# Kernel optimization log

Hardware: AMD Instinct MI355X
Metric: run time of the kernel (lower is better)

## Reference

```python
"""Hybrid diffusion / flow-matching backbone: DEPTH layers of a parallel-branch token-mixing block (short gated conv | bidirectional RWKV-7 time mixing | 2-D neighbourhood attention) merged by per-channel sigmoid gates, followed by a SwiGLU FFN. Both sub-layers use sandwich RMSNorm and adaLN shift/scale/gate modulation. Context tokens form an un-noised prefix processed by the same weights.

Inputs:  x (BATCH, SEQ, D_MODEL) latent tokens, c (BATCH, D_MODEL) conditioning vector,
         ctx (BATCH, CTX_LEN, D_MODEL) context tokens, c_ctx (D_MODEL,) learned context modulation vector,
         plus per-layer parameters stacked on a leading DEPTH axis.
Output:  (BATCH, SEQ, D_MODEL) latent stream after DEPTH layers.
"""
import jax, jax.numpy as jnp
from jax import lax

D_MODEL = 1024
BATCH = 8
SEQ = 8192
DEPTH = 2

GRID_W = 64
CTX_LEN = 256
N_BRANCH = 3
MIX_W = 512
HEAD_DIM = 64
N_HEADS = MIX_W // HEAD_DIM
CONV_WIDTH = 3
D_DECAY_LORA = 64
D_AAA_LORA = 64
D_GATE_LORA = 128
NA_ROWS = 8
NA_COLS = 16
D_FF = -(-(8 * D_MODEL) // (3 * 256)) * 256
ROPE_THETA = 10000.0
EPS = 1e-6
LN_X_EPS = 64e-5
NEG_INF = -1e30

C_CONV = 3 * MIX_W
C_RWKV = 3 * MIX_W + D_DECAY_LORA + D_AAA_LORA
C_ATTN = 3 * MIX_W
C_GATE = N_BRANCH * D_MODEL
D_IN = C_CONV + C_RWKV + D_GATE_LORA + C_ATTN + C_GATE
IN_SPLITS = [C_CONV, C_CONV + C_RWKV, C_CONV + C_RWKV + D_GATE_LORA, C_CONV + C_RWKV + D_GATE_LORA + C_ATTN]
RWKV_SPLITS = [MIX_W, 2 * MIX_W, 3 * MIX_W, 3 * MIX_W + D_DECAY_LORA]


def rms_norm(x, g):
    xf = x.astype(jnp.float32)
    y = xf * lax.rsqrt(jnp.mean(xf * xf, axis=-1, keepdims=True) + EPS)
    return (y * g.astype(jnp.float32)).astype(x.dtype)


def heads(t):
    return t.reshape(t.shape[:-1] + (N_HEADS, HEAD_DIM))


def shift_seq(z, offset):
    if offset == 1:
        return jnp.pad(z[:, :-1], ((0, 0), (1, 0), (0, 0)))
    return jnp.pad(z[:, 1:], ((0, 0), (0, 1), (0, 0)))


def short_conv_mixer(u, conv_w):
    b_gate, c_gate, h = jnp.split(u, 3, axis=-1)
    z = c_gate * h
    zc = conv_w[0] * shift_seq(z, 1) + conv_w[1] * z + conv_w[2] * shift_seq(z, -1)
    return b_gate * zc


def rwkv_scan_inputs(z, mu, w0, w2, a0, a2, k_k, k_a):
    f32 = jnp.float32
    per_dir = []
    for d, offset in enumerate((1, -1)):
        zd = z + mu[d] * (shift_seq(z, offset) - z)
        r, k, v, lw, la = jnp.split(zd, RWKV_SPLITS, axis=-1)
        w_log = -jax.nn.softplus(-(w0[d] + jnp.tanh(lw) @ w2[d])) - 0.5
        decay = jnp.exp(-jnp.exp(w_log.astype(f32)))
        a = jax.nn.sigmoid(a0[d] + la @ a2[d])
        kk = heads(k * k_k).astype(f32)
        kk = kk * lax.rsqrt(jnp.maximum(jnp.sum(kk * kk, axis=-1, keepdims=True), 1e-24))
        k = k * (1.0 + (a - 1.0) * k_a)
        seqs = [heads(t).astype(f32) for t in (r, decay, k, v)] + [-kk, kk * heads(a).astype(f32)]
        if d == 1:
            seqs = [jnp.flip(t, axis=1) for t in seqs]
        per_dir.append(seqs)
    return [jnp.stack(pair, axis=0).transpose(2, 0, 1, 3, 4) for pair in zip(*per_dir)]


def wkv_scan(state0, xs, emit):
    def step(S, inp):
        r, w, k, v, a, b = inp
        sa = jnp.einsum('dbhij,dbhj->dbhi', S, a)
        S = S * w[..., None, :] + sa[..., :, None] * b[..., None, :] + v[..., :, None] * k[..., None, :]
        y = jnp.einsum('dbhij,dbhj->dbhi', S, r) if emit else None
        return S, y
    return lax.scan(step, state0, tuple(xs))


def merge_dirs(t):
    return t[:, 0] + jnp.flip(t[:, 1], axis=0)


def rwkv_readout(ys, xs, lg, r_k, g2, lnx_g, lnx_b):
    f32 = jnp.float32
    r, k, v = xs[0], xs[2], xs[3]
    y = merge_dirs(ys)
    bonus = merge_dirs(jnp.sum(r * k * r_k.astype(f32), axis=-1, keepdims=True) * v)
    mean = jnp.mean(y, axis=-1, keepdims=True)
    var = jnp.mean(jnp.square(y - mean), axis=-1, keepdims=True)
    y = (y - mean) * lax.rsqrt(var + LN_X_EPS) * heads(lnx_g).astype(f32) + heads(lnx_b).astype(f32) + bonus
    T, B = y.shape[0], y.shape[1]
    y = y.transpose(1, 0, 2, 3).reshape(B, T, MIX_W).astype(lg.dtype)
    return y * (jax.nn.sigmoid(lg) @ g2)


def axial_rope(x, row, col):
    def rotate(xp, pos):
        half = xp.shape[-1] // 2
        freqs = ROPE_THETA ** (-jnp.arange(half, dtype=jnp.float32) / half)
        ang = pos.astype(jnp.float32)[:, None] * freqs
        cos, sin = jnp.cos(ang)[None, :, None, :], jnp.sin(ang)[None, :, None, :]
        x1, x2 = jnp.split(xp.astype(jnp.float32), 2, axis=-1)
        return jnp.concatenate([x1 * cos - x2 * sin, x1 * sin + x2 * cos], axis=-1)
    rd = HEAD_DIM // 2
    return jnp.concatenate([rotate(x[..., :rd], row), rotate(x[..., rd:], col)], axis=-1).astype(x.dtype)


def neighbourhood_attention(q, k, v, k_ctx, v_ctx, rpb):
    f32 = jnp.float32
    B, T = q.shape[0], q.shape[1]
    rows = T // GRID_W
    kh = min(NA_ROWS, rows)
    band = kh * GRID_W
    scale = HEAD_DIM ** -0.5
    t = jnp.arange(T)
    q_rot = axial_rope(q, t // GRID_W, t % GRID_W).transpose(0, 2, 1, 3)
    k_rot = axial_rope(k, t // GRID_W, t % GRID_W).transpose(0, 2, 1, 3)
    q_pl = q.transpose(0, 2, 1, 3)
    v_l = v.transpose(0, 2, 1, 3)
    kc = k_ctx.transpose(0, 2, 1, 3)
    vc = v_ctx.transpose(0, 2, 1, 3)
    key_col = jnp.arange(band) % GRID_W
    q_col = jnp.arange(GRID_W)
    col_start = jnp.clip(q_col - NA_COLS // 2, 0, GRID_W - NA_COLS)
    in_win = (key_col[None, :] >= col_start[:, None]) & (key_col[None, :] < col_start[:, None] + NA_COLS)
    dc = jnp.clip(key_col[None, :] - q_col[:, None] + NA_COLS - 1, 0, 2 * NA_COLS - 2)

    def row_block(i):
        row_start = jnp.clip(i - kh // 2, 0, rows - kh)
        qi = lax.dynamic_slice_in_dim(q_rot, i * GRID_W, GRID_W, axis=2)
        qpi = lax.dynamic_slice_in_dim(q_pl, i * GRID_W, GRID_W, axis=2)
        kb = lax.dynamic_slice_in_dim(k_rot, row_start * GRID_W, band, axis=2)
        vb = lax.dynamic_slice_in_dim(v_l, row_start * GRID_W, band, axis=2)
        dr = jnp.broadcast_to(row_start + jnp.arange(band) // GRID_W - i + NA_ROWS - 1, (GRID_W, band))
        bias = rpb[:, dr, dc].astype(f32)
        s_lat = jnp.einsum('bhqd,bhkd->bhqk', qi, kb).astype(f32) * scale + bias
        s_lat = jnp.where(in_win, s_lat, NEG_INF)
        s_ctx = jnp.einsum('bhqd,bhkd->bhqk', qpi, kc).astype(f32) * scale
        p = jax.nn.softmax(jnp.concatenate([s_lat, s_ctx], axis=-1), axis=-1).astype(v.dtype)
        return (jnp.einsum('bhqk,bhkd->bhqd', p[..., :band], vb)
                + jnp.einsum('bhqk,bhkd->bhqd', p[..., band:], vc))

    out = lax.map(row_block, jnp.arange(rows))
    return out.transpose(1, 0, 3, 2, 4).reshape(B, T, MIX_W)


def context_attention(q, k, v):
    s = jnp.einsum('blhd,bmhd->bhlm', q, k).astype(jnp.float32) * HEAD_DIM ** -0.5
    p = jax.nn.softmax(s, axis=-1).astype(v.dtype)
    out = jnp.einsum('bhlm,bmhd->blhd', p, v)
    return out.reshape(out.shape[0], out.shape[1], MIX_W)


def merge_branches(gate_u, branches, w_up, w_o):
    gates = jax.nn.sigmoid(gate_u.reshape(gate_u.shape[:-1] + (N_BRANCH, D_MODEL)))
    proj = jnp.einsum('btnm,nmd->btnd', jnp.stack(branches, axis=-2), w_up)
    return jnp.sum(gates * proj, axis=-2) @ w_o


def swiglu(h, w_in, w_out):
    a, b = jnp.split(h @ w_in, 2, axis=-1)
    return (jax.nn.silu(a) * b) @ w_out


def token_mixing(hx, hc, w_in, conv_w, rwkv_mu, rwkv_w0, rwkv_w2, rwkv_a0, rwkv_a2, rwkv_kk, rwkv_ka,
                 rwkv_rk, rwkv_g2, lnx_g, lnx_b, na_rpb, w_up, w_o, with_ctx_out):
    conv_x, rz_x, lg_x, att_x, gate_x = jnp.split(hx @ w_in, IN_SPLITS, axis=-1)
    conv_c, rz_c, lg_c, att_c, gate_c = jnp.split(hc @ w_in, IN_SPLITS, axis=-1)
    a_x = short_conv_mixer(conv_x, conv_w)
    B = hx.shape[0]
    state0 = jnp.zeros((2, B, N_HEADS, HEAD_DIM, HEAD_DIM), jnp.float32)
    xs_c = rwkv_scan_inputs(rz_c, rwkv_mu, rwkv_w0, rwkv_w2, rwkv_a0, rwkv_a2, rwkv_kk, rwkv_ka)
    state_c, ys_c = wkv_scan(state0, xs_c, with_ctx_out)
    xs_x = rwkv_scan_inputs(rz_x, rwkv_mu, rwkv_w0, rwkv_w2, rwkv_a0, rwkv_a2, rwkv_kk, rwkv_ka)
    _, ys_x = wkv_scan(state_c, xs_x, True)
    b_x = rwkv_readout(ys_x, xs_x, lg_x, rwkv_rk, rwkv_g2, lnx_g, lnx_b)
    q_x, k_x, v_x = [heads(t) for t in jnp.split(att_x, 3, axis=-1)]
    q_c, k_c, v_c = [heads(t) for t in jnp.split(att_c, 3, axis=-1)]
    c_x = neighbourhood_attention(q_x, k_x, v_x, k_c, v_c, na_rpb)
    y_x = merge_branches(gate_x, (a_x, b_x, c_x), w_up, w_o)
    if not with_ctx_out:
        return y_x, None
    a_c = short_conv_mixer(conv_c, conv_w)
    b_c = rwkv_readout(ys_c, xs_c, lg_c, rwkv_rk, rwkv_g2, lnx_g, lnx_b)
    c_c = context_attention(q_c, k_c, v_c)
    y_c = merge_branches(gate_c, (a_c, b_c, c_c), w_up, w_o)
    return y_x, y_c


def setup_inputs(seed: int = 0) -> dict:
    key = jax.random.key(seed)
    ks = jax.random.split(key, 26)
    f32 = jnp.float32
    def nrm(k, shape, s):
        return s * jax.random.normal(k, shape, f32)
    return {
        'x': nrm(ks[0], (BATCH, SEQ, D_MODEL), 1.0),
        'c': nrm(ks[1], (BATCH, D_MODEL), 1.0),
        'ctx': nrm(ks[2], (BATCH, CTX_LEN, D_MODEL), 1.0),
        'c_ctx': nrm(ks[3], (D_MODEL,), 1.0),
        'w_ada': nrm(ks[4], (DEPTH, D_MODEL, 6 * D_MODEL), D_MODEL ** -0.5),
        'b_ada': nrm(ks[5], (DEPTH, 6 * D_MODEL), 0.01),
        'norm_g': 1.0 + nrm(ks[6], (DEPTH, 4, D_MODEL), 0.05),
        'w_in': nrm(ks[7], (DEPTH, D_MODEL, D_IN), D_MODEL ** -0.5),
        'conv_w': nrm(ks[8], (DEPTH, CONV_WIDTH, MIX_W), CONV_WIDTH ** -0.5),
        'rwkv_mu': jax.random.uniform(ks[9], (DEPTH, 2, C_RWKV), f32, 0.0, 1.0),
        'rwkv_w0': jax.random.uniform(ks[10], (DEPTH, 2, MIX_W), f32, -6.0, 0.0),
        'rwkv_w2': nrm(ks[11], (DEPTH, 2, D_DECAY_LORA, MIX_W), 0.1 * D_DECAY_LORA ** -0.5),
        'rwkv_a0': nrm(ks[12], (DEPTH, 2, MIX_W), 0.1),
        'rwkv_a2': nrm(ks[13], (DEPTH, 2, D_AAA_LORA, MIX_W), 0.5 * D_AAA_LORA ** -0.5),
        'rwkv_kk': 0.85 + nrm(ks[14], (DEPTH, MIX_W), 0.05),
        'rwkv_ka': 1.0 + nrm(ks[15], (DEPTH, MIX_W), 0.05),
        'rwkv_rk': nrm(ks[16], (DEPTH, N_HEADS, HEAD_DIM), 0.1),
        'rwkv_g2': nrm(ks[17], (DEPTH, D_GATE_LORA, MIX_W), D_GATE_LORA ** -0.5),
        'lnx_g': 1.0 + nrm(ks[18], (DEPTH, MIX_W), 0.05),
        'lnx_b': nrm(ks[19], (DEPTH, MIX_W), 0.01),
        'na_rpb': nrm(ks[20], (DEPTH, N_HEADS, 2 * NA_ROWS - 1, 2 * NA_COLS - 1), 0.1),
        'w_up': nrm(ks[21], (DEPTH, N_BRANCH, MIX_W, D_MODEL), MIX_W ** -0.5),
        'w_o': nrm(ks[22], (DEPTH, D_MODEL, D_MODEL), D_MODEL ** -0.5),
        'w_ffn_in': nrm(ks[23], (DEPTH, D_MODEL, 2 * D_FF), D_MODEL ** -0.5),
        'w_ffn_out': nrm(ks[24], (DEPTH, D_FF, D_MODEL), D_FF ** -0.5),
    }


def reference(x, c, ctx, c_ctx, w_ada, b_ada, norm_g, w_in, conv_w, rwkv_mu, rwkv_w0, rwkv_w2, rwkv_a0,
              rwkv_a2, rwkv_kk, rwkv_ka, rwkv_rk, rwkv_g2, lnx_g, lnx_b, na_rpb, w_up, w_o, w_ffn_in, w_ffn_out):
    for l in range(DEPTH):
        with_ctx_out = l < DEPTH - 1
        mod_x = (jax.nn.silu(c) @ w_ada[l] + b_ada[l])[:, None, :]
        mod_c = jax.nn.silu(c_ctx) @ w_ada[l] + b_ada[l]
        sh1, sc1, gate1, sh2, sc2, gate2 = jnp.split(mod_x, 6, axis=-1)
        csh1, csc1, cgate1, csh2, csc2, cgate2 = jnp.split(mod_c, 6, axis=-1)
        hx = rms_norm(x, norm_g[l, 0]) * (1.0 + sc1) + sh1
        hc = rms_norm(ctx, norm_g[l, 0]) * (1.0 + csc1) + csh1
        y_x, y_c = token_mixing(hx, hc, w_in[l], conv_w[l], rwkv_mu[l], rwkv_w0[l], rwkv_w2[l], rwkv_a0[l],
                                rwkv_a2[l], rwkv_kk[l], rwkv_ka[l], rwkv_rk[l], rwkv_g2[l], lnx_g[l], lnx_b[l],
                                na_rpb[l], w_up[l], w_o[l], with_ctx_out)
        x = x + gate1 * rms_norm(y_x, norm_g[l, 1])
        hx = rms_norm(x, norm_g[l, 2]) * (1.0 + sc2) + sh2
        x = x + gate2 * rms_norm(swiglu(hx, w_ffn_in[l], w_ffn_out[l]), norm_g[l, 3])
        if with_ctx_out:
            ctx = ctx + cgate1 * rms_norm(y_c, norm_g[l, 1])
            hc = rms_norm(ctx, norm_g[l, 2]) * (1.0 + csc2) + csh2
            ctx = ctx + cgate2 * rms_norm(swiglu(hc, w_ffn_in[l], w_ffn_out[l]), norm_g[l, 3])
    return x
```

## Files before the change

### kernel.hip

```cpp
#include <hip/hip_runtime.h>
#include <hip/hip_cooperative_groups.h>
#include <cstdio>
namespace cg = cooperative_groups;

#ifndef MULTI_LAUNCH
#define MULTI_LAUNCH 0
#endif

typedef unsigned short bf16_t;
typedef short bf16x8 __attribute__((ext_vector_type(8)));
typedef float f32x4 __attribute__((ext_vector_type(4)));

constexpr int NB = 8, SEQ = 8192, DM = 1024, CTXL = 256;
constexpr int TL = NB * SEQ, TC = NB * CTXL, TT = TL + TC;
constexpr int DIN = 7936, DFF = 2816, NPROJ = 4864, MIXW = 512;
constexpr int NLAYER = 2;

constexpr size_t SZ_BTIN = (size_t)DIN * 1024 * 2, SZ_BTUP = (size_t)3072 * 512 * 2, SZ_BTO3 = (size_t)1024 * 3072 * 2,
                 SZ_BTF1 = (size_t)5632 * 1024 * 2, SZ_BTF2 = (size_t)1024 * 2816 * 2, SZ_BTG2 = (size_t)512 * 256 * 2;
constexpr size_t OFF_BTIN = 0, OFF_BTUP = OFF_BTIN + SZ_BTIN, OFF_BTO3 = OFF_BTUP + SZ_BTUP, OFF_BTF1 = OFF_BTO3 + SZ_BTO3,
                 OFF_BTF2 = OFF_BTF1 + SZ_BTF1, OFF_BTG2 = OFF_BTF2 + SZ_BTF2, OFF_MISC = OFF_BTG2 + SZ_BTG2;
constexpr size_t OFF_MOD = OFF_MISC;
constexpr size_t OFF_ROPE = OFF_MOD + (size_t)2 * 9 * 6144 * 4;
constexpr size_t OFF_CTXRES = OFF_MISC + (1u << 20);
constexpr size_t OFF_HX = OFF_CTXRES + (size_t)TC * 1024 * 4;
constexpr size_t SZ_HX = (size_t)TT * 1024 * 2;
constexpr size_t SZ_SEG = (size_t)TT * 1536 * 2;
constexpr size_t OFF_SCONV = OFF_HX + SZ_HX, OFF_SATTN = OFF_SCONV + SZ_SEG, OFF_SRKV = OFF_SATTN + SZ_SEG, OFF_SLORA = OFF_SRKV + SZ_SEG;
constexpr size_t OFF_BR = OFF_SLORA + (size_t)TT * 256 * 2;
constexpr size_t SZ_BR1 = (size_t)TT * 512 * 2;
constexpr size_t WS_END = OFF_BR + 3 * SZ_BR1;
constexpr size_t OFF_BON = OFF_SCONV;
constexpr size_t OFF_VT = OFF_SCONV + 2 * SZ_BR1;
constexpr size_t OFF_VTC = OFF_VT + (size_t)TL * 512 * 2;
constexpr size_t OFF_Y = OFF_HX;
constexpr size_t OFF_G = OFF_SCONV;
constexpr size_t OFF_H = OFF_SCONV;
constexpr size_t OFF_HXB = OFF_SRKV;

constexpr int LDS_BYTES = 144 * 1024;

struct Params {
    const float* in[25];
    float* out;
    unsigned char* ws;
    int ph_lo, ph_hi;
};
enum { I_X = 0, I_C, I_CTX, I_CCTX, I_WADA, I_BADA, I_NORMG, I_WIN, I_CONVW, I_MU, I_W0, I_W2, I_A0, I_A2, I_KK, I_KA, I_RK, I_G2, I_LNXG, I_LNXB, I_RPB, I_WUP, I_WO, I_WF1, I_WF2 };

__device__ __forceinline__ float bf2f(unsigned v16) { return __uint_as_float(v16 << 16); }
__device__ __forceinline__ float bflo(unsigned u) { return __uint_as_float(u << 16); }
__device__ __forceinline__ float bfhi(unsigned u) { return __uint_as_float(u & 0xffff0000u); }
__device__ __forceinline__ unsigned cvtpk(float lo, float hi) { unsigned r; asm volatile("v_cvt_pk_bf16_f32 %0, %1, %2" : "=v"(r) : "v"(lo), "v"(hi)); return r; }
__device__ __forceinline__ bf16_t f2bf(float f) { return (bf16_t)(cvtpk(f, 0.f) & 0xffffu); }
template <int CTRL> __device__ __forceinline__ float dpp(float x) { return __builtin_bit_cast(float, __builtin_amdgcn_mov_dpp(__builtin_bit_cast(int, x), CTRL, 0xf, 0xf, true)); }
constexpr int XOR1 = 0xB1, XOR2 = 0x4E, XOR7 = 0x141, XOR8 = 0x128;
__device__ __forceinline__ float sum8(float x) { x += dpp<XOR1>(x); x += dpp<XOR2>(x); x += dpp<XOR7>(x); return x; }
__device__ __forceinline__ float sum16(float x) { x = sum8(x); x += dpp<XOR8>(x); return x; }
__device__ __forceinline__ float xrow16_max(float x) {
    auto s = __builtin_amdgcn_permlane16_swap(__float_as_uint(x), __float_as_uint(x), false, false);
    x = fmaxf(__uint_as_float(s[0]), __uint_as_float(s[1]));
    auto t = __builtin_amdgcn_permlane32_swap(__float_as_uint(x), __float_as_uint(x), false, false);
    return fmaxf(__uint_as_float(t[0]), __uint_as_float(t[1]));
}
__device__ __forceinline__ float xrow16_sum(float x) {
    auto s = __builtin_amdgcn_permlane16_swap(__float_as_uint(x), __float_as_uint(x), false, false);
    x = __uint_as_float(s[0]) + __uint_as_float(s[1]);
    auto t = __builtin_amdgcn_permlane32_swap(__float_as_uint(x), __float_as_uint(x), false, false);
    return __uint_as_float(t[0]) + __uint_as_float(t[1]);
}
__device__ __forceinline__ float wave_sum(float x) { return xrow16_sum(sum16(x)); }
template <class T> __device__ __forceinline__ T* lnd(T* q) { const unsigned long long v = (unsigned long long)q; unsigned lo = __builtin_amdgcn_readfirstlane((unsigned)v), hi = __builtin_amdgcn_readfirstlane((unsigned)(v >> 32)); asm volatile("" : "+s"(lo), "+s"(hi)); return (T*)(((unsigned long long)hi << 32) | lo); }
__device__ __forceinline__ int my_tid() { int t = threadIdx.x; asm volatile("" : "+v"(t)); return t; }
__device__ __forceinline__ int my_bid() { int t = __builtin_amdgcn_readfirstlane(blockIdx.x); asm volatile("" : "+s"(t)); return t; }
__device__ __forceinline__ int my_nb() { int t = __builtin_amdgcn_readfirstlane(gridDim.x); asm volatile("" : "+s"(t)); return t; }
__device__ __forceinline__ float sigmoidf_(float x) { return 1.f / (1.f + __expf(-x)); }
__device__ __forceinline__ float tanh_fast(float x) { return 1.f - 2.f / (1.f + __expf(2.f * x)); }

namespace pg8 {
#define PG8_LAS __attribute__((address_space(3)))
constexpr int BM = 256, BK = 64, HALF = 128, HTB = HALF * BK * 2, STAGE_BYTES = 8 * HTB, NXCD = 8, WGM = 8;
__host__ __device__ __forceinline__ int lds_byte(int r, int c) { const int st = (r >> 4) * 2 + (c >> 5), rr = r & 15, cc = c & 31, ob = rr * 64 + cc * 2; return st * 1024 + (ob ^ (((ob >> 9) & 1) << 5)); }
__host__ __device__ __forceinline__ void stage_rc(int b, int& R, int& C) { const int st = b / 1024, sb = b % 1024, swz = sb ^ (((sb >> 9) & 1) << 5); R = (st >> 1) * 16 + swz / 64; C = (st & 1) * 32 + (swz % 64) / 2; }
struct Unit { int pm, pn; };
struct Gemm { const bf16_t* A; const bf16_t* Bt; int M, N, K, lda; int a_div; size_t a_bstride; };
struct StaticOrder {
    int nM, nN, nwg, G, c;
    __host__ __device__ void init(int M, int N, int G_, int c_) { nM = M / BM; nN = N / BM; nwg = nM * nN; G = G_; c = c_; }
    __host__ __device__ bool next(int i, Unit& u) const {
        const long L = (long)i * G + c; if (L >= nwg) return false;
        int wgid = (int)L; { const int q = nwg / NXCD, r = nwg % NXCD, xcd = wgid % NXCD, off = wgid / NXCD; wgid = (xcd < r ? xcd * (q + 1) : r * (q + 1) + (xcd - r) * q) + off; }
        const int nig = WGM * nN, gid = wgid / nig, fm = gid * WGM, gsz = (nM - fm) < WGM ? (nM - fm) : WGM;
        u.pm = fm + ((wgid % nig) % gsz); u.pn = (wgid % nig) / gsz; return true;
    }
};

template <class Epi>
__device__ __forceinline__ void gemm_phase(PG8_LAS unsigned char* lds, const Gemm g, const StaticOrder& S, const Epi& E) {
    const int tid = my_tid(), wid = __builtin_amdgcn_readfirstlane(tid >> 6), lane = tid & 63, wr = wid >> 2, wc = wid & 3, fr = lane & 15, fq = lane >> 4;
    const int K = g.K, nt = K / BK, lda = g.lda;
    unsigned voffA[2], voffB[2];
#pragma unroll
    for (int i = 0; i < 2; ++i) { int R, C; stage_rc(tid * 16 + i * 8192, R, C);
        voffA[i] = (unsigned)(R * lda + C) * 2u; voffB[i] = (unsigned)(R * K + C) * 2u; }
    const size_t kstep = (size_t)(BK * 2);
    const size_t hsA = (size_t)HALF * lda * 2, hsB = (size_t)HALF * K * 2;
    const size_t tsA = 2 * hsA, tsB = 2 * hsB;
    const unsigned ldsw = (unsigned)wid * 1024u;
    const int aoff = lds_byte(wr * 64 + fr, fq * 8), boff = lds_byte(wc * 32 + fr, fq * 8);
#define PG8_SA(b, h) (((b) * 2 + (h)) * HTB)
#define PG8_SB(b, h) ((4 + (b) * 2 + (h)) * HTB)
#define PG8_STAGE(bufoff, gbase, voff) do { _Pragma("unroll") for (int _i = 0; _i < 2; ++_i) \
        __builtin_amdgcn_global_load_lds((const unsigned*)((const char*)(gbase) + (voff)[_i]), (PG8_LAS unsigned*)(lds + (bufoff) + ldsw + _i * 8192), 16, 0, 0); } while (0)
#define PG8_LDA(dst, b, h) do { _Pragma("unroll") for (int m = 0; m < 4; ++m) _Pragma("unroll") for (int k = 0; k < 2; ++k) dst[m][k] = *(const PG8_LAS bf16x8*)(lds + PG8_SA(b, h) + aoff + m * 2048 + k * 1024); } while (0)
#define PG8_LDB(dst, b, h) do { _Pragma("unroll") for (int n = 0; n < 2; ++n) _Pragma("unroll") for (int k = 0; k < 2; ++k) dst[n][k] = *(const PG8_LAS bf16x8*)(lds + PG8_SB(b, h) + boff + n * 2048 + k * 1024); } while (0)
#define PG8_MMA(ai, bj, At, Bt) do { __builtin_amdgcn_s_setprio(1); _Pragma("unroll") for (int m = 0; m < 4; ++m) _Pragma("unroll") for (int n = 0; n < 2; ++n) _Pragma("unroll") for (int k = 0; k < 2; ++k) \
        acc[ai][bj][m][n] = __builtin_amdgcn_mfma_f32_16x16x32_bf16(Bt[n][k], At[m][k], acc[ai][bj][m][n], 0, 0, 0); __builtin_amdgcn_s_setprio(0); } while (0)
#define PG8_WAIT_V(n) asm volatile("s_waitcnt vmcnt(" #n ")" ::: "memory")
#define PG8_WAIT_L(n) asm volatile("s_waitcnt lgkmcnt(" #n ")" ::: "memory")
#define PG8_BAR __builtin_amdgcn_s_barrier()
#define PG8_SCHED __builtin_amdgcn_sched_barrier(0)
#define PG8_APTR(u) ((const char*)g.A + (size_t)((u).pn / g.a_div) * g.a_bstride + (size_t)(u).pm * tsA)
    Unit cur, nxt; int ui = 0;
    if (!S.next(0, cur)) return;
    f32x4 acc[2][2][4][2];
#pragma unroll
    for (int a = 0; a < 2; ++a)
#pragma unroll
        for (int b = 0; b < 2; ++b)
#pragma unroll
            for (int m = 0; m < 4; ++m)
#pragma unroll
                for (int n = 0; n < 2; ++n) acc[a][b][m][n] = (f32x4){0.f, 0.f, 0.f, 0.f};
    bf16x8 At[4][2], B0[2][2], B1[2][2];
    const char* cA = PG8_APTR(cur); const char* cB = (const char*)g.Bt + (size_t)cur.pn * tsB;
    PG8_STAGE(PG8_SB(0, 0), cB, voffB); PG8_STAGE(PG8_SA(0, 0), cA, voffA); PG8_STAGE(PG8_SB(0, 1), cB + hsB, voffB); PG8_STAGE(PG8_SA(0, 1), cA + hsA, voffA);
    if (wr == 1) PG8_BAR;
    PG8_WAIT_V(4); PG8_BAR;
    PG8_STAGE(PG8_SB(1, 0), cB + kstep, voffB); PG8_STAGE(PG8_SA(1, 0), cA + kstep, voffA); PG8_STAGE(PG8_SB(1, 1), cB + hsB + kstep, voffB);
    PG8_WAIT_V(6); PG8_BAR;
    for (;;) {
        const bool has_next = S.next(ui + 1, nxt);
        const char* nA = has_next ? PG8_APTR(nxt) : cA; const char* nB = has_next ? (const char*)g.Bt + (size_t)nxt.pn * tsB : cB;
        for (int t = 0; t < nt; t += 2) {
            const bool last = (t == nt - 2);
            const char* a1 = cA + (size_t)(t + 1) * kstep;
            const char* a2 = last ? nA : cA + (size_t)(t + 2) * kstep; const char* b2 = last ? nB : cB + (size_t)(t + 2) * kstep;
            const char* a3 = a2 + kstep; const char* b3 = b2 + kstep;
            PG8_LDB(B0, 0, 0); PG8_SCHED; PG8_LDA(At, 0, 0); PG8_STAGE(PG8_SA(1, 1), a1 + hsA, voffA);
            PG8_WAIT_L(8); PG8_BAR; PG8_WAIT_L(0); PG8_MMA(0, 0, At, B0); PG8_BAR; PG8_SCHED;
            PG8_LDB(B1, 0, 1); PG8_STAGE(PG8_SB(0, 0), b2, voffB);
            PG8_BAR; PG8_WAIT_L(0); PG8_MMA(0, 1, At, B1); PG8_BAR;
            PG8_LDA(At, 0, 1); PG8_STAGE(PG8_SA(0, 0), a2, voffA);
            PG8_BAR; PG8_WAIT_L(0); PG8_MMA(1, 0, At, B0); PG8_BAR; PG8_SCHED;
            PG8_STAGE(PG8_SB(0, 1), b2 + hsB, voffB);
            PG8_WAIT_V(6); PG8_BAR; PG8_MMA(1, 1, At, B1); PG8_BAR;
            PG8_LDB(B0, 1, 0); PG8_SCHED; PG8_LDA(At, 1, 0); PG8_STAGE(PG8_SA(0, 1), a2 + hsA, voffA);
            PG8_WAIT_L(8); PG8_BAR; PG8_WAIT_L(0); PG8_MMA(0, 0, At, B0); PG8_BAR; PG8_SCHED;
            PG8_LDB(B1, 1, 1); PG8_STAGE(PG8_SB(1, 0), b3, voffB);
            PG8_BAR; PG8_WAIT_L(0); PG8_MMA(0, 1, At, B1); PG8_BAR;
            PG8_LDA(At, 1, 1); PG8_STAGE(PG8_SA(1, 0), a3, voffA);
            PG8_BAR; PG8_WAIT_L(0); PG8_MMA(1, 0, At, B0); PG8_BAR; PG8_SCHED;
            PG8_STAGE(PG8_SB(1, 1), b3 + hsB, voffB);
            PG8_WAIT_V(6); PG8_BAR; PG8_MMA(1, 1, At, B1); PG8_BAR;
        }
        E(acc, cur, wr, wc, fr, fq);
        if (!has_next) break;
#pragma unroll
        for (int a = 0; a < 2; ++a)
#pragma unroll
            for (int b = 0; b < 2; ++b)
#pragma unroll
                for (int m = 0; m < 4; ++m)
#pragma unroll
                    for (int n = 0; n < 2; ++n) acc[a][b][m][n] = (f32x4){0.f, 0.f, 0.f, 0.f};
        cur = nxt; cA = nA; cB = nB; ++ui;
    }
    PG8_WAIT_V(0);
    if (wr == 0) PG8_BAR;
    PG8_BAR;
#undef PG8_SA
#undef PG8_SB
#undef PG8_STAGE
#undef PG8_LDA
#undef PG8_LDB
#undef PG8_MMA
#undef PG8_WAIT_V
#undef PG8_WAIT_L
#undef PG8_BAR
#undef PG8_SCHED
#undef PG8_APTR
}

template <class F> struct EpiT {
    F f;
    __device__ __forceinline__ void operator()(const f32x4 (&acc)[2][2][4][2], const Unit& u, int wr, int wc, int fr, int fq) const {
        const int row0 = u.pm * BM + wr * 64 + fr;
#pragma unroll
        for (int ai = 0; ai < 2; ++ai)
#pragma unroll
            for (int m = 0; m < 4; ++m) {
                const int row = row0 + ai * HALF + m * 16;
#pragma unroll
                for (int bj = 0; bj < 2; ++bj) f(row, u.pn, bj * HALF + wc * 32 + fq * 4, acc[ai][bj][m][0], acc[ai][bj][m][1]);
            }
    }
};
}


__device__ __forceinline__ void st4bf(bf16_t* p, f32x4 v) { *(uint2*)p = make_uint2(cvtpk(v[0], v[1]), cvtpk(v[2], v[3])); }

struct FProj {
    unsigned char* ws;
    __device__ __forceinline__ void operator()(int row, int pn, int cw, f32x4 v0, f32x4 v1) const {
        bf16_t* p;
        if (pn < 18) { const int seg = pn / 6; p = (bf16_t*)(ws + OFF_SCONV + (size_t)seg * SZ_SEG) + (size_t)row * 1536 + (pn - seg * 6) * 256 + cw; }
        else p = (bf16_t*)(ws + OFF_SLORA) + (size_t)row * 256 + cw;
        st4bf(p, v0); st4bf(p + 16, v1);
    }
};
struct FPlain { bf16_t* O; int ld;
    __device__ __forceinline__ void operator()(int row, int pn, int cw, f32x4 v0, f32x4 v1) const {
        bf16_t* p = O + (size_t)row * ld + pn * 256 + cw; st4bf(p, v0); st4bf(p + 16, v1); } };
struct FSig { bf16_t* O; int ld;
    __device__ __forceinline__ void operator()(int row, int pn, int cw, f32x4 v0, f32x4 v1) const {
        bf16_t* p = O + (size_t)row * ld + pn * 256 + cw;
#pragma unroll
        for (int j = 0; j < 4; ++j) { v0[j] = sigmoidf_(v0[j]); v1[j] = sigmoidf_(v1[j]); }
        st4bf(p, v0); st4bf(p + 16, v1); } };
struct FMulG { bf16_t* G; int ld;
    __device__ __forceinline__ void operator()(int row, int pn, int cw, f32x4 v0, f32x4 v1) const {
        bf16_t* p = G + (size_t)row * ld + pn * 256 + cw;
        const uint2 g0 = *(const uint2*)p, g1 = *(const uint2*)(p + 16);
        v0[0] *= bflo(g0.x); v0[1] *= bfhi(g0.x); v0[2] *= bflo(g0.y); v0[3] *= bfhi(g0.y);
        v1[0] *= bflo(g1.x); v1[1] *= bfhi(g1.x); v1[2] *= bflo(g1.y); v1[3] *= bfhi(g1.y);
        st4bf(p, v0); st4bf(p + 16, v1); } };
struct FSwiglu { bf16_t* H;
    __device__ __forceinline__ void operator()(int row, int pn, int cw, f32x4 a, f32x4 b) const {
        const int hc = pn * 128 + (cw >> 5) * 16 + (cw & 15);
        f32x4 o;
#pragma unroll
        for (int j = 0; j < 4; ++j) o[j] = a[j] * sigmoidf_(a[j]) * b[j];
        st4bf(H + (size_t)row * DFF + hc, o); } };

template <class F>
__device__ __forceinline__ void run_gemm(unsigned char* smem, const bf16_t* A, int lda, const bf16_t* Bt, int N, int K, int a_div, size_t a_bstride, const F& f, int G, int c) {
    pg8::Gemm g; g.A = A; g.Bt = Bt; g.M = TT; g.N = N; g.K = K; g.lda = lda; g.a_div = a_div; g.a_bstride = a_bstride;
    pg8::StaticOrder S; S.init(TT, N, G, c);
    pg8::EpiT<F> E{f};
    pg8::gemm_phase(( PG8_LAS unsigned char*)smem, g, S, E);
}

__device__ __forceinline__ int mapcol(int mode, int n) {
    if (mode == 1) return n < 1536 ? n : (n < 3072 ? n + 1792 : (n < 4864 ? n - 1536 : n));
    if (mode == 2) { const int g = n >> 5, w = n & 31; return w < 16 ? 16 * g + w : DFF + 16 * g + (w - 16); }
    return n;
}
__device__ void xpose(const float* __restrict__ src, int src_ld, int K, int N, bf16_t* __restrict__ dst, int dst_ld, int dst_koff, int mode, float* tile, int rot) {
    const int ntk = K / 64, ntn = N / 64, tid = my_tid();
    const int bid = (int)((my_bid() + (unsigned)rot) % my_nb());
    for (int t = bid; t < ntk * ntn; t += my_nb()) {
        const int tk = t % ntk, tn = t / ntk;
#pragma unroll
        for (int p = 0; p < 8; ++p) { const int k = p * 8 + (tid >> 6), n = tid & 63;
            tile[k * 65 + n] = src[(size_t)(tk * 64 + k) * src_ld + mapcol(mode, tn * 64 + n)]; }
        __syncthreads();
#pragma unroll
        for (int p = 0; p < 8; ++p) { const int n = p * 8 + (tid >> 6), k = tid & 63;
            dst[(size_t)(tn * 64 + n) * dst_ld + dst_koff + tk * 64 + k] = f2bf(tile[k * 65 + n]); }
        __syncthreads();
    }
}
__device__ void convert_weights(const Params& p, int l, float* tile) {
    unsigned char* ws = lnd(p.ws);
    xpose(lnd(p.in[I_WIN]) + (size_t)l * 1024 * DIN, DIN, 1024, DIN, (bf16_t*)(ws + OFF_BTIN), 1024, 0, 1, tile, 0);
    for (int b = 0; b < 3; ++b) xpose(lnd(p.in[I_WUP]) + ((size_t)l * 3 + b) * 512 * 1024, 1024, 512, 1024, (bf16_t*)(ws + OFF_BTUP) + (size_t)b * 1024 * 512, 512, 0, 0, tile, 64 + b * 64);
    for (int b = 0; b < 3; ++b) xpose(lnd(p.in[I_WO]) + (size_t)l * 1024 * 1024, 1024, 1024, 1024, (bf16_t*)(ws + OFF_BTO3), 3072, b * 1024, 0, tile, 0);
    xpose(lnd(p.in[I_WF1]) + (size_t)l * 1024 * 2 * DFF, 2 * DFF, 1024, 2 * DFF, (bf16_t*)(ws + OFF_BTF1), 1024, 0, 2, tile, 0);
    xpose(lnd(p.in[I_WF2]) + (size_t)l * DFF * 1024, 1024, DFF, 1024, (bf16_t*)(ws + OFF_BTF2), DFF, 0, 0, tile, 128);
    xpose(lnd(p.in[I_G2]) + (size_t)l * 128 * 512, 512, 128, 512, (bf16_t*)(ws + OFF_BTG2), 256, 128, 0, tile, 200);
    bf16_t* g2 = (bf16_t*)(ws + OFF_BTG2);
    for (int i = my_bid() * 512 + my_tid(); i < 512 * 128; i += my_nb() * 512) g2[(i >> 7) * 256 + (i & 127)] = 0;
}

__device__ void prologue_mods(const Params& p, float* lds) {
    float* sc = lds;
    float* red = lds + 9 * 1024;
    const int tid = my_tid();
    for (int e = tid; e < 9 * 1024; e += 512) { const int v = e >> 10, k = e & 1023; const float x = v < 8 ? lnd(p.in[I_C])[v * 1024 + k] : lnd(p.in[I_CCTX])[k]; sc[e] = x * sigmoidf_(x); }
    __syncthreads();
    const int kg = tid >> 4, cl = tid & 15;
    float* mod = (float*)(lnd(p.ws) + OFF_MOD);
    for (int cgp = my_bid(); cgp < 2 * 384; cgp += my_nb()) {
        const int l = cgp / 384, col = (cgp % 384) * 16 + cl;
        float acc[9];
#pragma unroll
        for (int v = 0; v < 9; ++v) acc[v] = 0.f;
        const float* w = lnd(p.in[I_WADA]) + (size_t)l * 1024 * 6144 + col;
        for (int k = kg * 32; k < kg * 32 + 32; ++k) { const float wv = w[(size_t)k * 6144];
#pragma unroll
            for (int v = 0; v < 9; ++v) acc[v] += sc[v * 1024 + k] * wv; }
#pragma unroll
        for (int v = 0; v < 9; ++v) red[(kg * 16 + cl) * 9 + v] = acc[v];
        __syncthreads();
        if (tid < 144) { const int c2 = tid / 9, v = tid % 9; float s = 0.f;
            for (int g = 0; g < 32; ++g) s += red[(g * 16 + c2) * 9 + v];
            const int cc = (cgp % 384) * 16 + c2;
            mod[((size_t)l * 9 + v) * 6144 + cc] = s + lnd(p.in[I_BADA])[l * 6144 + cc]; }
        __syncthreads();
    }
    float* rope = (float*)(lnd(p.ws) + OFF_ROPE);
    for (int i = my_bid() * 512 + tid; i < 192 * 16; i += my_nb() * 512) {
        const int pos = i >> 4, j = i & 15; const int pp = pos < 128 ? pos : pos - 128;
        const float fr = exp2f(-(float)j * 0.83048202372f);
        const float ang = (float)pp * fr;
        rope[i] = __cosf(ang); rope[192 * 16 + i] = __sinf(ang);
    }
}

__device__ void rowwise(const Params& p, const float* xs_lat, const float* xs_ctx, float* xd_lat, float* xd_ctx,
                        const bf16_t* Y, const float* gy, const float* modY, int gate_chunk,
                        bf16_t* HXo, const float* gh, const float* modH, int sh_chunk, int sc_chunk) {
    const int tid = my_tid(); const int lane = tid & 63, gw = my_bid() * 8 + (tid >> 6), nw = my_nb() * 8;
    for (int row = gw; row < TT; row += nw) {
        const bool lat = row < TL;
        const int v = lat ? (row >> 13) : 8;
        const float* xr = lat ? xs_lat + (size_t)row * 1024 : xs_ctx + (size_t)(row - TL) * 1024;
        float4 x[4];
#pragma unroll
        for (int i = 0; i < 4; ++i) x[i] = *(const float4*)(xr + i * 256 + lane * 4);
        if (Y) {
            float y[16]; float ss = 0.f;
#pragma unroll
            for (int i = 0; i < 4; ++i) { const uint2 u = *(const uint2*)(Y + (size_t)row * 1024 + i * 256 + lane * 4);
                y[4 * i] = bflo(u.x); y[4 * i + 1] = bfhi(u.x); y[4 * i + 2] = bflo(u.y); y[4 * i + 3] = bfhi(u.y); }
#pragma unroll
            for (int i = 0; i < 16; ++i) ss += y[i] * y[i];
            ss = wave_sum(ss);
            const float rn = rsqrtf(ss * (1.f / 1024.f) + 1e-6f);
            const float* gt = modY + (size_t)v * 6144 + gate_chunk * 1024;
#pragma unroll
            for (int i = 0; i < 4; ++i) { const int c = i * 256 + lane * 4; const float4 g = *(const float4*)(gy + c), t = *(const float4*)(gt + c);
                x[i].x += t.x * (y[4 * i] * rn * g.x); x[i].y += t.y * (y[4 * i + 1] * rn * g.y); x[i].z += t.z * (y[4 * i + 2] * rn * g.z); x[i].w += t.w * (y[4 * i + 3] * rn * g.w); }
            float* xw = lat ? xd_lat + (size_t)row * 1024 : xd_ctx + (size_t)(row - TL) * 1024;
#pragma unroll
            for (int i = 0; i < 4; ++i) *(float4*)(xw + i * 256 + lane * 4) = x[i];
        }
        if (HXo) {
            float ss = 0.f;
#pragma unroll
            for (int i = 0; i < 4; ++i) ss += x[i].x * x[i].x + x[i].y * x[i].y + x[i].z * x[i].z + x[i].w * x[i].w;
            ss = wave_sum(ss);
            const float rn = rsqrtf(ss * (1.f / 1024.f) + 1e-6f);
            const float* sh = modH + (size_t)v * 6144 + sh_chunk * 1024; const float* scp = modH + (size_t)v * 6144 + sc_chunk * 1024;
#pragma unroll
            for (int i = 0; i < 4; ++i) { const int c = i * 256 + lane * 4; const float4 g = *(const float4*)(gh + c), a = *(const float4*)(scp + c), b = *(const float4*)(sh + c);
                const float o0 = x[i].x * rn * g.x * (1.f + a.x) + b.x, o1 = x[i].y * rn * g.y * (1.f + a.y) + b.y, o2 = x[i].z * rn * g.z * (1.f + a.z) + b.z, o3 = x[i].w * rn * g.w * (1.f + a.w) + b.w;
                *(uint2*)(HXo + (size_t)row * 1024 + c) = make_uint2(cvtpk(o0, o1), cvtpk(o2, o3)); }
        }
    }
}

__device__ __forceinline__ void unpack8(const uint4 u, float* f) { f[0] = bflo(u.x); f[1] = bfhi(u.x); f[2] = bflo(u.y); f[3] = bfhi(u.y); f[4] = bflo(u.z); f[5] = bfhi(u.z); f[6] = bflo(u.w); f[7] = bfhi(u.w); }
__device__ __forceinline__ uint4 pack8(const float* f) { return make_uint4(cvtpk(f[0], f[1]), cvtpk(f[2], f[3]), cvtpk(f[4], f[5]), cvtpk(f[6], f[7])); }

__device__ void phase_elem(const Params& p, int l) {
    unsigned char* ws = lnd(p.ws);
    const bf16_t* SC = (const bf16_t*)(ws + OFF_SCONV);
    bf16_t* SA = (bf16_t*)(ws + OFF_SATTN);
    bf16_t* SL = (bf16_t*)(ws + OFF_SLORA);
    bf16_t* BR0 = (bf16_t*)(ws + OFF_BR);
    bf16_t* BR2 = (bf16_t*)(ws + OFF_BR + 2 * SZ_BR1);
    const float* cw = lnd(p.in[I_CONVW]) + (size_t)l * 3 * 512;
    const float* rope = (const float*)(ws + OFF_ROPE);
    const size_t gt = (size_t)my_bid() * 512 + my_tid(), gn = (size_t)my_nb() * 512;
    for (size_t idx = gt; idx < (size_t)TT * 64; idx += gn) {
        const int row = (int)(idx >> 6), c8 = (int)(idx & 63) * 8;
        bool hp, hn;
        if (row < TL) { const int t = row & 8191; hp = t > 0; hn = t < 8191; } else { const int t = (row - TL) & 255; hp = t > 0; hn = t < 255; }
        float z[3][8];
#pragma unroll
        for (int o = 0; o < 3; ++o) {
            const bool ok = o == 1 || (o == 0 ? hp : hn);
            if (ok) { const bf16_t* r = SC + (size_t)(row + o - 1) * 1536; float c[8], h[8]; unpack8(*(const uint4*)(r + 512 + c8), c); unpack8(*(const uint4*)(r + 1024 + c8), h);
#pragma unroll
                for (int e = 0; e < 8; ++e) z[o][e] = c[e] * h[e]; }
            else {
#pragma unroll
                for (int e = 0; e < 8; ++e) z[o][e] = 0.f; }
        }
        float bg[8], o8[8]; unpack8(*(const uint4*)(SC + (size_t)row * 1536 + c8), bg);
#pragma unroll
        for (int e = 0; e < 8; ++e) o8[e] = bg[e] * (cw[c8 + e] * z[0][e] + cw[512 + c8 + e] * z[1][e] + cw[1024 + c8 + e] * z[2][e]);
        *(uint4*)(BR0 + (size_t)row * 512 + c8) = pack8(o8);
    }
    for (size_t idx = gt; idx < (size_t)TL * 64; idx += gn) {
        const int row = (int)(idx >> 6), rem = (int)(idx & 63);
        const int which = rem >> 5, head = (rem >> 2) & 7, part = (rem >> 1) & 1, sub = rem & 1;
        const int t = row & 8191; const int pos = part == 0 ? (t >> 6) : 128 + (t & 63);
        const float* cs = rope + pos * 16 + sub * 8; const float* sn = cs + 192 * 16;
        const int off = which * 512 + head * 64 + part * 32 + sub * 8;
        const bf16_t* src = SA + (size_t)row * 1536 + off;
        float x1[8], x2[8], o1[8], o2[8]; unpack8(*(const uint4*)src, x1); unpack8(*(const uint4*)(src + 16), x2);
#pragma unroll
        for (int e = 0; e < 8; ++e) { o1[e] = x1[e] * cs[e] - x2[e] * sn[e]; o2[e] = x1[e] * sn[e] + x2[e] * cs[e]; }
        bf16_t* dst = which == 0 ? BR2 + (size_t)row * 512 + head * 64 + part * 32 + sub * 8 : SA + (size_t)row * 1536 + off;
        *(uint4*)dst = pack8(o1); *(uint4*)(dst + 16) = pack8(o2);
    }
    for (size_t idx = gt; idx < (size_t)TT * 16; idx += gn) {
        const int row = (int)(idx >> 4), c8 = 128 + (int)(idx & 15) * 8;
        bf16_t* q = SL + (size_t)row * 256 + c8; float f[8]; unpack8(*(const uint4*)q, f);
#pragma unroll
        for (int e = 0; e < 8; ++e) f[e] = sigmoidf_(f[e]);
        *(uint4*)q = pack8(f);
    }
}

__device__ void phase_vt(const Params& p, float* lds) {
    unsigned char* ws = lnd(p.ws);
    const bf16_t* SA = (const bf16_t*)(ws + OFF_SATTN);
    bf16_t* VT = (bf16_t*)(ws + OFF_VT); bf16_t* VTC = (bf16_t*)(ws + OFF_VTC);
    bf16_t* tile = (bf16_t*)lds;
    const int tid = my_tid();
    const int nlat = 8 * 8 * 128, nall = nlat + 8 * 8 * 4;
    for (int it = my_bid(); it < nall; it += my_nb()) {
        int b, h, t0, rowbase, tlen; bf16_t* dst;
        if (it < nlat) { b = it >> 10; h = (it >> 7) & 7; t0 = (it & 127) * 64; rowbase = b * 8192 + t0; tlen = 8192; dst = VT + ((size_t)(b * 8 + h) * 64) * 8192 + t0; }
        else { const int j = it - nlat; b = j >> 5; h = (j >> 2) & 7; t0 = (j & 3) * 64; rowbase = TL + b * 256 + t0; tlen = 256; dst = VTC + ((size_t)(b * 8 + h) * 64) * 256 + t0; }
        { const int tk = tid >> 3, d8 = (tid & 7) * 8;
          const uint4 u = *(const uint4*)(SA + (size_t)(rowbase + tk) * 1536 + 1024 + h * 64 + d8);
          bf16_t* tp = tile + tk * 66 + d8; ((unsigned*)tp)[0] = u.x; ((unsigned*)tp)[1] = u.y; ((unsigned*)tp)[2] = u.z; ((unsigned*)tp)[3] = u.w; }
        __syncthreads();
        { const int d = tid >> 3, k8 = (tid & 7) * 8;
          unsigned o[4];
#pragma unroll
          for (int e = 0; e < 4; ++e) o[e] = (unsigned)tile[(k8 + 2 * e) * 66 + d] | ((unsigned)tile[(k8 + 2 * e + 1) * 66 + d] << 16);
          *(uint4*)(dst + (size_t)d * tlen + k8) = make_uint4(o[0], o[1], o[2], o[3]); }
        __syncthreads();
    }
}

__device__ void attn_wave(const Params& p, const float* rpb_l  , bool is_ctx, int b, int h, int i, int g) {
    unsigned char* ws = lnd(p.ws);
    const bf16_t* SA = (const bf16_t*)(ws + OFF_SATTN);
    bf16_t* BR2 = (bf16_t*)(ws + OFF_BR + 2 * SZ_BR1);
    const bf16_t* VT = (const bf16_t*)(ws + OFF_VT) + ((size_t)(b * 8 + h) * 64) * 8192;
    const bf16_t* VTC = (const bf16_t*)(ws + OFF_VTC) + ((size_t)(b * 8 + h) * 64) * 256;
    const int lane = my_tid() & 63, ql = lane & 15, g4 = lane >> 4;
    const int koff = 8 * (ql >> 2) + (ql & 3);
    int rowq, qcol = 0;
    if (is_ctx) rowq = TL + b * 256 + g * 16 + ql; else { qcol = g * 16 + ql; rowq = b * 8192 + i * 64 + qcol; }
    bf16x8 qp[2], qr[2];
    qp[0] = *(const bf16x8*)(SA + (size_t)rowq * 1536 + h * 64 + g4 * 8); qp[1] = *(const bf16x8*)(SA + (size_t)rowq * 1536 + h * 64 + 32 + g4 * 8);
    float m_run = -1e30f, l_run = 0.f;
    f32x4 O[4];
#pragma unroll
    for (int mt = 0; mt < 4; ++mt) O[mt] = (f32x4){0.f, 0.f, 0.f, 0.f};
    const f32x4 zero4 = (f32x4){0.f, 0.f, 0.f, 0.f};
    if (!is_ctx) {
        qr[0] = *(const bf16x8*)(BR2 + (size_t)rowq * 512 + h * 64 + g4 * 8); qr[1] = *(const bf16x8*)(BR2 + (size_t)rowq * 512 + h * 64 + 32 + g4 * 8);
        const int row_start = min(max(i - 4, 0), 120), c0 = min(max(16 * g - 8, 0), 32), col_start = min(max(qcol - 8, 0), 48);
        const float* rb = rpb_l + h * 465;
        for (int r = 0; r < 8; ++r) {
            const int krow = row_start + r, t0 = krow * 64 + c0;
            const bf16_t* kp0 = SA + (size_t)(b * 8192 + t0 + koff) * 1536 + 512 + h * 64 + g4 * 8; const bf16_t* kp1 = kp0 + (size_t)4 * 1536;
            const bf16x8 k00 = *(const bf16x8*)kp0, k01 = *(const bf16x8*)(kp0 + 32), k10 = *(const bf16x8*)kp1, k11 = *(const bf16x8*)(kp1 + 32);
            bf16x8 vf[4];
#pragma unroll
            for (int mt = 0; mt < 4; ++mt) vf[mt] = *(const bf16x8*)(VT + (size_t)(mt * 16 + ql) * 8192 + t0 + 8 * g4);
            f32x4 s0 = __builtin_amdgcn_mfma_f32_16x16x32_bf16(k00, qr[0], zero4, 0, 0, 0); s0 = __builtin_amdgcn_mfma_f32_16x16x32_bf16(k01, qr[1], s0, 0, 0, 0);
            f32x4 s1 = __builtin_amdgcn_mfma_f32_16x16x32_bf16(k10, qr[0], zero4, 0, 0, 0); s1 = __builtin_amdgcn_mfma_f32_16x16x32_bf16(k11, qr[1], s1, 0, 0, 0);
            const float* rbr = rb + (krow - i + 7) * 31;
            float sc[8]; float mx = -1e30f;
#pragma unroll
            for (int e = 0; e < 8; ++e) {
                const int kc = c0 + 8 * g4 + e; const int dc = min(max(kc - qcol + 15, 0), 30);
                const float raw = e < 4 ? s0[e & 3] : s1[e & 3];
                const bool inw = kc >= col_start && kc < col_start + 16;
                sc[e] = inw ? raw * 0.125f + rbr[dc] : -1e30f; mx = fmaxf(mx, sc[e]);
            }
            mx = xrow16_max(mx);
            const float m_new = fmaxf(m_run, mx), alpha = __expf(m_run - m_new); m_run = m_new;
            float ps = 0.f;
#pragma unroll
            for (int e = 0; e < 8; ++e) { sc[e] = __expf(sc[e] - m_new); ps += sc[e]; }
            l_run = l_run * alpha + ps;
            bf16x8 pf; { const unsigned u0 = cvtpk(sc[0], sc[1]), u1 = cvtpk(sc[2], sc[3]), u2 = cvtpk(sc[4], sc[5]), u3 = cvtpk(sc[6], sc[7]);
                typedef unsigned u32x4 __attribute__((ext_vector_type(4))); const u32x4 uu = {u0, u1, u2, u3}; pf = __builtin_bit_cast(bf16x8, uu); }
#pragma unroll
            for (int mt = 0; mt < 4; ++mt) { O[mt] *= alpha; O[mt] = __builtin_amdgcn_mfma_f32_16x16x32_bf16(vf[mt], pf, O[mt], 0, 0, 0); }
        }
    }
    for (int sp = 0; sp < 8; ++sp) {
        const bf16_t* kp0 = SA + (size_t)(TL + b * 256 + sp * 32 + koff) * 1536 + 512 + h * 64 + g4 * 8; const bf16_t* kp1 = kp0 + (size_t)4 * 1536;
        const bf16x8 k00 = *(const bf16x8*)kp0, k01 = *(const bf16x8*)(kp0 + 32), k10 = *(const bf16x8*)kp1, k11 = *(const bf16x8*)(kp1 + 32);
        bf16x8 vf[4];
#pragma unroll
        for (int mt = 0; mt < 4; ++mt) vf[mt] = *(const bf16x8*)(VTC + (size_t)(mt * 16 + ql) * 256 + sp * 32 + 8 * g4);
        f32x4 s0 = __builtin_amdgcn_mfma_f32_16x16x32_bf16(k00, qp[0], zero4, 0, 0, 0); s0 = __builtin_amdgcn_mfma_f32_16x16x32_bf16(k01, qp[1], s0, 0, 0, 0);
        f32x4 s1 = __builtin_amdgcn_mfma_f32_16x16x32_bf16(k10, qp[0], zero4, 0, 0, 0); s1 = __builtin_amdgcn_mfma_f32_16x16x32_bf16(k11, qp[1], s1, 0, 0, 0);
        float sc[8]; float mx = -1e30f;
#pragma unroll
        for (int e = 0; e < 8; ++e) { sc[e] = (e < 4 ? s0[e & 3] : s1[e & 3]) * 0.125f; mx = fmaxf(mx, sc[e]); }
        mx = xrow16_max(mx);
        const float m_new = fmaxf(m_run, mx), alpha = __expf(m_run - m_new); m_run = m_new;
        float ps = 0.f;
#pragma unroll
        for (int e = 0; e < 8; ++e) { sc[e] = __expf(sc[e] - m_new); ps += sc[e]; }
        l_run = l_run * alpha + ps;
        bf16x8 pf; { const unsigned u0 = cvtpk(sc[0], sc[1]), u1 = cvtpk(sc[2], sc[3]), u2 = cvtpk(sc[4], sc[5]), u3 = cvtpk(sc[6], sc[7]);
            typedef unsigned u32x4 __attribute__((ext_vector_type(4))); const u32x4 uu = {u0, u1, u2, u3}; pf = __builtin_bit_cast(bf16x8, uu); }
#pragma unroll
        for (int mt = 0; mt < 4; ++mt) { O[mt] *= alpha; O[mt] = __builtin_amdgcn_mfma_f32_16x16x32_bf16(vf[mt], pf, O[mt], 0, 0, 0); }
    }
    const float inv = 1.f / xrow16_sum(l_run);
#pragma unroll
    for (int mt = 0; mt < 4; ++mt) st4bf(BR2 + (size_t)rowq * 512 + h * 64 + mt * 16 + 4 * g4, O[mt] * inv);
}

__device__ void phase_attn(const Params& p, int l, float* lds, int ab, int nab) {
    const int tid = my_tid(), w = tid >> 6;
    const float* rpb = lnd(p.in[I_RPB]) + (size_t)l * 8 * 465;
    for (int e = tid; e < 8 * 465; e += 512) lds[e] = rpb[e];
    __syncthreads();
    const int nlat = 8 * 128 * 4, nall = nlat + (l == 0 ? 128 : 0);
    for (int u = ab; u < nall; u += nab) {
        if (u < nlat) { const int b = u >> 9, i = (u >> 2) & 127, hp = u & 3; attn_wave(p, lds, false, b, 2 * hp + (w >> 2), i, w & 3); }
        else { const int j = u - nlat; const int b = j >> 4, hp = (j >> 2) & 3, qq = j & 3; attn_wave(p, lds, true, b, 2 * hp + (w >> 2), 0, 4 * qq + (w & 3)); }
    }
    __syncthreads();
}

constexpr int CH = 32;
__device__ void scan_head(const Params& p, int l, int hd, float* lds) {
    unsigned char* ws = lnd(p.ws);
    const bf16_t* SR = (const bf16_t*)(ws + OFF_SRKV);
    const bf16_t* SL = (const bf16_t*)(ws + OFF_SLORA);
    const int tid = my_tid();
    const int d = hd >> 6, b = (hd >> 3) & 7, h = hd & 7;
    bf16_t* BON = (bf16_t*)(ws + OFF_BON) + (size_t)d * TT * 512;
    bf16_t* YO = (bf16_t*)(ws + OFF_Y) + (size_t)d * TT * 512;
    float* w2s = lds; float* a2s = w2s + 4096;
    float* cR = a2s + 4096; float* cW = cR + CH * 64; float* cK = cW + CH * 64; float* cV = cK + CH * 64; float* cA = cV + CH * 64; float* cB = cA + CH * 64;
    float* tl = cB + CH * 64; float* lam = tl + CH * 64; float* Yl = lam + CH * 64; float* hp = Yl + CH * 64;
    __syncthreads();
    {
        const float* w2 = lnd(p.in[I_W2]) + (size_t)(l * 2 + d) * 64 * 512 + h * 64; const float* a2 = lnd(p.in[I_A2]) + (size_t)(l * 2 + d) * 64 * 512 + h * 64;
        for (int e = tid; e < 4096; e += 512) { const int j = e >> 6, i = e & 63; w2s[e] = w2[j * 512 + i]; a2s[e] = a2[j * 512 + i]; }
        if (tid < 64) {
            const float* mu = lnd(p.in[I_MU]) + (size_t)(l * 2 + d) * 1664;
            hp[0 * 64 + tid] = lnd(p.in[I_W0])[(l * 2 + d) * 512 + h * 64 + tid];
            hp[1 * 64 + tid] = lnd(p.in[I_A0])[(l * 2 + d) * 512 + h * 64 + tid];
            hp[2 * 64 + tid] = lnd(p.in[I_KK])[l * 512 + h * 64 + tid];
            hp[3 * 64 + tid] = lnd(p.in[I_KA])[l * 512 + h * 64 + tid];
            hp[4 * 64 + tid] = lnd(p.in[I_RK])[(l * 8 + h) * 64 + tid];
            hp[5 * 64 + tid] = mu[h * 64 + tid];
            hp[6 * 64 + tid] = mu[512 + h * 64 + tid];
            hp[7 * 64 + tid] = mu[1024 + h * 64 + tid];
            hp[8 * 64 + tid] = mu[1536 + tid];
            hp[9 * 64 + tid] = mu[1600 + tid];
        }
    }
    __syncthreads();
    float S[8];
#pragma unroll
    for (int e = 0; e < 8; ++e) S[e] = 0.f;
    const int irow = tid >> 3, js = tid & 7;
    const int slp = tid >> 4, c4 = tid & 15;
    for (int chunk = 0; chunk < (CTXL + SEQ) / CH; ++chunk) {
        const int s = chunk * CH + slp;
        int row, nrow; bool nv;
        if (s < CTXL) { const int li = d ? (CTXL - 1 - s) : s; row = TL + b * CTXL + li; nv = d ? (li < CTXL - 1) : (li > 0); }
        else { const int t = d ? (SEQ - 1 - (s - CTXL)) : (s - CTXL); row = b * SEQ + t; nv = d ? (t < SEQ - 1) : (t > 0); }
        nrow = d ? row + 1 : row - 1;
        float rm[4], km[4], vm[4];
        {
            const uint2 z2 = make_uint2(0u, 0u);
            const uint2 lw = *(const uint2*)(SL + (size_t)row * 256 + 4 * c4), la = *(const uint2*)(SL + (size_t)row * 256 + 64 + 4 * c4);
            const uint2 lwn = nv ? *(const uint2*)(SL + (size_t)nrow * 256 + 4 * c4) : z2, lan = nv ? *(const uint2*)(SL + (size_t)nrow * 256 + 64 + 4 * c4) : z2;
            const float x[4] = {bflo(lw.x), bfhi(lw.x), bflo(lw.y), bfhi(lw.y)}, xn[4] = {bflo(lwn.x), bfhi(lwn.x), bflo(lwn.y), bfhi(lwn.y)};
            const float y[4] = {bflo(la.x), bfhi(la.x), bflo(la.y), bfhi(la.y)}, yn[4] = {bflo(lan.x), bfhi(lan.x), bflo(lan.y), bfhi(lan.y)};
#pragma unroll
            for (int e = 0; e < 4; ++e) { tl[slp * 64 + 4 * c4 + e] = tanh_fast(x[e] + hp[8 * 64 + 4 * c4 + e] * (xn[e] - x[e])); lam[slp * 64 + 4 * c4 + e] = y[e] + hp[9 * 64 + 4 * c4 + e] * (yn[e] - y[e]); }
            const bf16_t* pr = SR + (size_t)row * 1536 + h * 64 + 4 * c4; const bf16_t* pn = SR + (size_t)nrow * 1536 + h * 64 + 4 * c4;
            const uint2 r0 = *(const uint2*)pr, k0 = *(const uint2*)(pr + 512), v0 = *(const uint2*)(pr + 1024);
            const uint2 r1 = nv ? *(const uint2*)pn : z2, k1 = nv ? *(const uint2*)(pn + 512) : z2, v1 = nv ? *(const uint2*)(pn + 1024) : z2;
            const float ra[4] = {bflo(r0.x), bfhi(r0.x), bflo(r0.y), bfhi(r0.y)}, rb[4] = {bflo(r1.x), bfhi(r1.x), bflo(r1.y), bfhi(r1.y)};
            const float ka[4] = {bflo(k0.x), bfhi(k0.x), bflo(k0.y), bfhi(k0.y)}, kb[4] = {bflo(k1.x), bfhi(k1.x), bflo(k1.y), bfhi(k1.y)};
            const float va[4] = {bflo(v0.x), bfhi(v0.x), bflo(v0.y), bfhi(v0.y)}, vb[4] = {bflo(v1.x), bfhi(v1.x), bflo(v1.y), bfhi(v1.y)};
#pragma unroll
            for (int e = 0; e < 4; ++e) { const int i = 4 * c4 + e;
                rm[e] = ra[e] + hp[5 * 64 + i] * (rb[e] - ra[e]); km[e] = ka[e] + hp[6 * 64 + i] * (kb[e] - ka[e]); vm[e] = va[e] + hp[7 * 64 + i] * (vb[e] - va[e]); }
        }
        __syncthreads();
        {
            float wl[4], al[4];
#pragma unroll
            for (int e = 0; e < 4; ++e) { wl[e] = hp[0 * 64 + 4 * c4 + e]; al[e] = hp[1 * 64 + 4 * c4 + e]; }
            for (int j4 = 0; j4 < 16; ++j4) {
                const float4 tv = *(const float4*)(tl + slp * 64 + 4 * j4), lv = *(const float4*)(lam + slp * 64 + 4 * j4);
                const float tj[4] = {tv.x, tv.y, tv.z, tv.w}, lj[4] = {lv.x, lv.y, lv.z, lv.w};
#pragma unroll
                for (int jj = 0; jj < 4; ++jj) { const float4 wv = *(const float4*)(w2s + (4 * j4 + jj) * 64 + 4 * c4), av = *(const float4*)(a2s + (4 * j4 + jj) * 64 + 4 * c4);
                    wl[0] += tj[jj] * wv.x; wl[1] += tj[jj] * wv.y; wl[2] += tj[jj] * wv.z; wl[3] += tj[jj] * wv.w;
                    al[0] += lj[jj] * av.x; al[1] += lj[jj] * av.y; al[2] += lj[jj] * av.z; al[3] += lj[jj] * av.w; }
            }
            float kk[4], ss = 0.f, rk = 0.f, ag[4], kmod[4];
#pragma unroll
            for (int e = 0; e < 4; ++e) { const int i = 4 * c4 + e;
                const float x = -wl[e]; const float sp = fmaxf(x, 0.f) + __logf(1.f + __expf(-fabsf(x)));
                const float wlog = -sp - 0.5f; cW[slp * 64 + i] = __expf(-__expf(wlog));
                ag[e] = sigmoidf_(al[e]);
                kk[e] = km[e] * hp[2 * 64 + i]; ss += kk[e] * kk[e];
                kmod[e] = km[e] * (1.f + (ag[e] - 1.f) * hp[3 * 64 + i]);
                rk += rm[e] * kmod[e] * hp[4 * 64 + i]; }
            ss = sum16(ss); rk = sum16(rk);
            const float rn = rsqrtf(fmaxf(ss, 1e-24f));
            float bo[4];
#pragma unroll
            for (int e = 0; e < 4; ++e) { const int i = 4 * c4 + e; kk[e] *= rn;
                cR[slp * 64 + i] = rm[e]; cK[slp * 64 + i] = kmod[e]; cV[slp * 64 + i] = vm[e]; cA[slp * 64 + i] = -kk[e]; cB[slp * 64 + i] = kk[e] * ag[e]; bo[e] = rk * vm[e]; }
            *(uint2*)(BON + (size_t)row * 512 + h * 64 + 4 * c4) = make_uint2(cvtpk(bo[0], bo[1]), cvtpk(bo[2], bo[3]));
        }
        __syncthreads();
        for (int sl = 0; sl < CH; ++sl) {
            const float4 a0 = *(const float4*)(cA + sl * 64 + 8 * js), a1 = *(const float4*)(cA + sl * 64 + 8 * js + 4);
            const float4 w0 = *(const float4*)(cW + sl * 64 + 8 * js), w1 = *(const float4*)(cW + sl * 64 + 8 * js + 4);
            const float4 k0 = *(const float4*)(cK + sl * 64 + 8 * js), k1 = *(const float4*)(cK + sl * 64 + 8 * js + 4);
            const float4 b0 = *(const float4*)(cB + sl * 64 + 8 * js), b1 = *(const float4*)(cB + sl * 64 + 8 * js + 4);
            const float4 r0 = *(const float4*)(cR + sl * 64 + 8 * js), r1 = *(const float4*)(cR + sl * 64 + 8 * js + 4);
            const float vv = cV[sl * 64 + irow];
            float sa = S[0] * a0.x + S[1] * a0.y + S[2] * a0.z + S[3] * a0.w + S[4] * a1.x + S[5] * a1.y + S[6] * a1.z + S[7] * a1.w;
            sa = sum8(sa);
            S[0] = S[0] * w0.x + (vv * k0.x + sa * b0.x); S[1] = S[1] * w0.y + (vv * k0.y + sa * b0.y); S[2] = S[2] * w0.z + (vv * k0.z + sa * b0.z); S[3] = S[3] * w0.w + (vv * k0.w + sa * b0.w);
            S[4] = S[4] * w1.x + (vv * k1.x + sa * b1.x); S[5] = S[5] * w1.y + (vv * k1.y + sa * b1.y); S[6] = S[6] * w1.z + (vv * k1.z + sa * b1.z); S[7] = S[7] * w1.w + (vv * k1.w + sa * b1.w);
            float y = S[0] * r0.x + S[1] * r0.y + S[2] * r0.z + S[3] * r0.w + S[4] * r1.x + S[5] * r1.y + S[6] * r1.z + S[7] * r1.w;
            y = sum8(y);
            if (js == 0) Yl[sl * 64 + irow] = y;
        }
        __syncthreads();
        { const float4 yv = *(const float4*)(Yl + slp * 64 + 4 * c4);
          *(uint2*)(YO + (size_t)row * 512 + h * 64 + 4 * c4) = make_uint2(cvtpk(yv.x, yv.y), cvtpk(yv.z, yv.w)); }
    }
    __syncthreads();
}


typedef float f32x2 __attribute__((ext_vector_type(2)));
struct StepOps { f32x2 a[4], w[4], k[4], b[4], r[4]; float v0, v1; };
__device__ __forceinline__ void ld_step(StepOps& X, const float* buf, int sl, int js, int i0) {
    const float* q = buf + sl * 64 + 8 * js;
    const float4 r0 = *(const float4*)(q), r1 = *(const float4*)(q + 4);
    const float4 w0 = *(const float4*)(q + 2048), w1 = *(const float4*)(q + 2048 + 4);
    const float4 k0 = *(const float4*)(q + 4096), k1 = *(const float4*)(q + 4096 + 4);
    const float4 a0 = *(const float4*)(q + 8192), a1 = *(const float4*)(q + 8192 + 4);
    const float4 b0 = *(const float4*)(q + 10240), b1 = *(const float4*)(q + 10240 + 4);
    X.r[0] = (f32x2){r0.x, r0.y}; X.r[1] = (f32x2){r0.z, r0.w}; X.r[2] = (f32x2){r1.x, r1.y}; X.r[3] = (f32x2){r1.z, r1.w};
    X.w[0] = (f32x2){w0.x, w0.y}; X.w[1] = (f32x2){w0.z, w0.w}; X.w[2] = (f32x2){w1.x, w1.y}; X.w[3] = (f32x2){w1.z, w1.w};
    X.k[0] = (f32x2){k0.x, k0.y}; X.k[1] = (f32x2){k0.z, k0.w}; X.k[2] = (f32x2){k1.x, k1.y}; X.k[3] = (f32x2){k1.z, k1.w};
    X.a[0] = (f32x2){a0.x, a0.y}; X.a[1] = (f32x2){a0.z, a0.w}; X.a[2] = (f32x2){a1.x, a1.y}; X.a[3] = (f32x2){a1.z, a1.w};
    X.b[0] = (f32x2){b0.x, b0.y}; X.b[1] = (f32x2){b0.z, b0.w}; X.b[2] = (f32x2){b1.x, b1.y}; X.b[3] = (f32x2){b1.z, b1.w};
    X.v0 = buf[6144 + sl * 64 + i0]; X.v1 = buf[6144 + sl * 64 + i0 + 32];
}
__device__ __forceinline__ void do_step(const StepOps& X, f32x2 (&S0)[4], f32x2 (&S1)[4], float* yl, int sl, int js, int i0) {
    f32x2 t0 = S0[0] * X.a[0], t1 = S1[0] * X.a[0];
#pragma unroll
    for (int e = 1; e < 4; ++e) { t0 = S0[e] * X.a[e] + t0; t1 = S1[e] * X.a[e] + t1; }
    const float sa0 = sum8(t0.x + t0.y), sa1 = sum8(t1.x + t1.y);
#pragma unroll
    for (int e = 0; e < 4; ++e) {
        const f32x2 u0 = X.b[e] * sa0 + X.k[e] * X.v0, u1 = X.b[e] * sa1 + X.k[e] * X.v1;
        S0[e] = S0[e] * X.w[e] + u0; S1[e] = S1[e] * X.w[e] + u1;
    }
    f32x2 y0 = S0[0] * X.r[0], y1 = S1[0] * X.r[0];
#pragma unroll
    for (int e = 1; e < 4; ++e) { y0 = S0[e] * X.r[e] + y0; y1 = S1[e] * X.r[e] + y1; }
    const float ys0 = sum8(y0.x + y0.y), ys1 = sum8(y1.x + y1.y);
    if (js == 0) { yl[sl * 64 + i0] = ys0; yl[sl * 64 + i0 + 32] = ys1; }
}
__device__ __forceinline__ void step_row(int d, int b, int s, int& row, int& nrow, bool& nv) {
    if (s < CTXL) { const int li = d ? (CTXL - 1 - s) : s; row = TL + b * CTXL + li; nv = d ? (li < CTXL - 1) : (li > 0); }
    else { const int t = d ? (SEQ - 1 - (s - CTXL)) : (s - CTXL); row = b * SEQ + t; nv = d ? (t < SEQ - 1) : (t > 0); }
    nrow = d ? row + 1 : row - 1;
}
__device__ __forceinline__ void mix8(const uint4 z, const uint4 zn, const float* mu, float* o) {
    float a[8], bb[8]; unpack8(z, a); unpack8(zn, bb);
#pragma unroll
    for (int e = 0; e < 8; ++e) o[e] = a[e] + mu[e] * (bb[e] - a[e]);
}

__device__ void scan_head2(const Params& p, int l, int hd, unsigned char* smem) {
    unsigned char* ws = lnd(p.ws);
    const bf16_t* SR = (const bf16_t*)(ws + OFF_SRKV);
    const bf16_t* SL = (const bf16_t*)(ws + OFF_SLORA);
    const int tid = my_tid();
    const int wv = __builtin_amdgcn_readfirstlane(tid >> 6), lane = tid & 63;
    const int d = hd >> 6, b = (hd >> 3) & 7, h = hd & 7;
    bf16_t* BON = (bf16_t*)(ws + OFF_BON) + (size_t)d * TT * 512;
    bf16_t* YO = (bf16_t*)(ws + OFF_Y) + (size_t)d * TT * 512;
    float* bufs = (float*)smem;
    float* yls = bufs + 2 * 12288;
    unsigned char* pscr = smem + 114688;
    float* hp = (float*)(smem + 139264);
    constexpr int NCH = (CTXL + SEQ) / 32;
    __syncthreads();
    if (tid < 64) {
        const float* mu = lnd(p.in[I_MU]) + (size_t)(l * 2 + d) * 1664;
        hp[0 * 64 + tid] = lnd(p.in[I_W0])[(l * 2 + d) * 512 + h * 64 + tid];
        hp[1 * 64 + tid] = lnd(p.in[I_A0])[(l * 2 + d) * 512 + h * 64 + tid];
        hp[2 * 64 + tid] = lnd(p.in[I_KK])[l * 512 + h * 64 + tid];
        hp[3 * 64 + tid] = lnd(p.in[I_KA])[l * 512 + h * 64 + tid];
        hp[4 * 64 + tid] = lnd(p.in[I_RK])[(l * 8 + h) * 64 + tid];
        hp[5 * 64 + tid] = mu[h * 64 + tid];
        hp[6 * 64 + tid] = mu[512 + h * 64 + tid];
        hp[7 * 64 + tid] = mu[1024 + h * 64 + tid];
        hp[8 * 64 + tid] = mu[1536 + tid];
        hp[9 * 64 + tid] = mu[1600 + tid];
    }
    __syncthreads();
    if (wv < 4) {
        const int js = lane & 7, i0 = wv * 8 + (lane >> 3);
        f32x2 S0[4], S1[4];
#pragma unroll
        for (int e = 0; e < 4; ++e) { S0[e] = (f32x2){0.f, 0.f}; S1[e] = (f32x2){0.f, 0.f}; }
        __syncthreads();
        for (int c = 0; c < NCH; ++c) {
            const float* buf = bufs + (c & 1) * 12288; float* yl = yls + (c & 1) * 2048;
            StepOps A0, A1;
            ld_step(A0, buf, 0, js, i0);
            for (int sl = 0; sl < 32; sl += 2) {
                ld_step(A1, buf, sl + 1, js, i0);
                do_step(A0, S0, S1, yl, sl, js, i0);
                ld_step(A0, buf, min(sl + 2, 31), js, i0);
                do_step(A1, S0, S1, yl, sl + 1, js, i0);
            }
            __syncthreads();
        }
    } else {
        const int pw = wv - 4, s8 = lane >> 3, c8 = lane & 7, ql = lane & 15, g4 = lane >> 4;
        bf16_t* tlb = (bf16_t*)(pscr + pw * 6144); bf16_t* lmb = tlb + 512; float* wlf = (float*)(tlb + 1024); float* alf = wlf + 512;
        bf16x8 bw[4][2], ba[4][2];
        {
            const float* w2 = lnd(p.in[I_W2]) + (size_t)(l * 2 + d) * 64 * 512 + h * 64; const float* a2 = lnd(p.in[I_A2]) + (size_t)(l * 2 + d) * 64 * 512 + h * 64;
#pragma unroll
            for (int nt = 0; nt < 4; ++nt)
#pragma unroll
                for (int ks = 0; ks < 2; ++ks) {
                    float fw[8], fa[8];
#pragma unroll
                    for (int jj = 0; jj < 8; ++jj) { const int j = ks * 32 + 8 * g4 + jj; fw[jj] = w2[j * 512 + nt * 16 + ql]; fa[jj] = a2[j * 512 + nt * 16 + ql]; }
                    const uint4 uw = pack8(fw), ua = pack8(fa);
                    bw[nt][ks] = __builtin_bit_cast(bf16x8, uw); ba[nt][ks] = __builtin_bit_cast(bf16x8, ua);
                }
        }
        const f32x4 zero4 = (f32x4){0.f, 0.f, 0.f, 0.f};
        for (int c = -1; c < NCH; ++c) {
            if (c > 0) {
                int row, nrow; bool nv; step_row(d, b, (c - 1) * 32 + 8 * pw + s8, row, nrow, nv);
                const float* yl = yls + ((c - 1) & 1) * 2048 + (8 * pw + s8) * 64 + 8 * c8;
                const float4 y0 = *(const float4*)yl, y1 = *(const float4*)(yl + 4);
                *(uint4*)(YO + (size_t)row * 512 + h * 64 + 8 * c8) = make_uint4(cvtpk(y0.x, y0.y), cvtpk(y0.z, y0.w), cvtpk(y1.x, y1.y), cvtpk(y1.z, y1.w));
            }
            if (c + 1 < NCH) {
                float* buf = bufs + ((c + 1) & 1) * 12288;
                int row, nrow; bool nv; step_row(d, b, (c + 1) * 32 + 8 * pw + s8, row, nrow, nv);
                const uint4 z4 = make_uint4(0u, 0u, 0u, 0u);
                float rm[8], km[8], vm[8];
                {
                    const bf16_t* pl = SL + (size_t)row * 256 + 8 * c8; const bf16_t* pln = SL + (size_t)nrow * 256 + 8 * c8;
                    const uint4 lw = *(const uint4*)pl, la = *(const uint4*)(pl + 64);
                    const uint4 lwn = nv ? *(const uint4*)pln : z4, lan = nv ? *(const uint4*)(pln + 64) : z4;
                    const bf16_t* pr = SR + (size_t)row * 1536 + h * 64 + 8 * c8; const bf16_t* pn = SR + (size_t)nrow * 1536 + h * 64 + 8 * c8;
                    const uint4 r0 = *(const uint4*)pr, k0 = *(const uint4*)(pr + 512), v0 = *(const uint4*)(pr + 1024);
                    const uint4 r1 = nv ? *(const uint4*)pn : z4, k1 = nv ? *(const uint4*)(pn + 512) : z4, v1 = nv ? *(const uint4*)(pn + 1024) : z4;
                    float lwm[8], lam8[8];
                    mix8(lw, lwn, hp + 8 * 64 + 8 * c8, lwm); mix8(la, lan, hp + 9 * 64 + 8 * c8, lam8);
#pragma unroll
                    for (int e = 0; e < 8; ++e) lwm[e] = tanh_fast(lwm[e]);
                    *(uint4*)(tlb + s8 * 64 + 8 * c8) = pack8(lwm); *(uint4*)(lmb + s8 * 64 + 8 * c8) = pack8(lam8);
                    mix8(r0, r1, hp + 5 * 64 + 8 * c8, rm); mix8(k0, k1, hp + 6 * 64 + 8 * c8, km); mix8(v0, v1, hp + 7 * 64 + 8 * c8, vm);
                }
                asm volatile("s_waitcnt lgkmcnt(0)" ::: "memory");
                {
                    const bf16x8 aw0 = *(const bf16x8*)(tlb + (ql & 7) * 64 + 8 * g4), aw1 = *(const bf16x8*)(tlb + (ql & 7) * 64 + 32 + 8 * g4);
                    const bf16x8 aa0 = *(const bf16x8*)(lmb + (ql & 7) * 64 + 8 * g4), aa1 = *(const bf16x8*)(lmb + (ql & 7) * 64 + 32 + 8 * g4);
#pragma unroll
                    for (int nt = 0; nt < 4; ++nt) {
                        f32x4 cw = __builtin_amdgcn_mfma_f32_16x16x32_bf16(aw0, bw[nt][0], zero4, 0, 0, 0); cw = __builtin_amdgcn_mfma_f32_16x16x32_bf16(aw1, bw[nt][1], cw, 0, 0, 0);
                        f32x4 ca = __builtin_amdgcn_mfma_f32_16x16x32_bf16(aa0, ba[nt][0], zero4, 0, 0, 0); ca = __builtin_amdgcn_mfma_f32_16x16x32_bf16(aa1, ba[nt][1], ca, 0, 0, 0);
                        if (g4 < 2) {
#pragma unroll
                            for (int v = 0; v < 4; ++v) { wlf[(4 * g4 + v) * 64 + nt * 16 + ql] = cw[v]; alf[(4 * g4 + v) * 64 + nt * 16 + ql] = ca[v]; }
                        }
                    }
                }
                asm volatile("s_waitcnt lgkmcnt(0)" ::: "memory");
                {
                    float wl[8], al[8];
                    { const float4 x0 = *(const float4*)(wlf + s8 * 64 + 8 * c8), x1 = *(const float4*)(wlf + s8 * 64 + 8 * c8 + 4), y0 = *(const float4*)(alf + s8 * 64 + 8 * c8), y1 = *(const float4*)(alf + s8 * 64 + 8 * c8 + 4);
                      wl[0] = x0.x; wl[1] = x0.y; wl[2] = x0.z; wl[3] = x0.w; wl[4] = x1.x; wl[5] = x1.y; wl[6] = x1.z; wl[7] = x1.w;
                      al[0] = y0.x; al[1] = y0.y; al[2] = y0.z; al[3] = y0.w; al[4] = y1.x; al[5] = y1.y; al[6] = y1.z; al[7] = y1.w; }
                    float dec[8], ag[8], kk[8], kmod[8], ss = 0.f, rk = 0.f;
#pragma unroll
                    for (int e = 0; e < 8; ++e) { const int i = 8 * c8 + e;
                        const float x = -(wl[e] + hp[i]); const float sp = fmaxf(x, 0.f) + __logf(1.f + __expf(-fabsf(x)));
                        dec[e] = __expf(-__expf(-sp - 0.5f));
                        ag[e] = sigmoidf_(al[e] + hp[64 + i]);
                        kk[e] = km[e] * hp[2 * 64 + i]; ss += kk[e] * kk[e];
                        kmod[e] = km[e] * (1.f + (ag[e] - 1.f) * hp[3 * 64 + i]);
                        rk += rm[e] * kmod[e] * hp[4 * 64 + i]; }
                    ss = sum8(ss); rk = sum8(rk);
                    const float rn = rsqrtf(fmaxf(ss, 1e-24f));
                    float av[8], bv[8], bo[8];
#pragma unroll
                    for (int e = 0; e < 8; ++e) { kk[e] *= rn; av[e] = -kk[e]; bv[e] = kk[e] * ag[e]; bo[e] = rk * vm[e]; }
                    float* q = buf + (8 * pw + s8) * 64 + 8 * c8;
                    *(float4*)(q) = make_float4(rm[0], rm[1], rm[2], rm[3]); *(float4*)(q + 4) = make_float4(rm[4], rm[5], rm[6], rm[7]);
                    *(float4*)(q + 2048) = make_float4(dec[0], dec[1], dec[2], dec[3]); *(float4*)(q + 2048 + 4) = make_float4(dec[4], dec[5], dec[6], dec[7]);
                    *(float4*)(q + 4096) = make_float4(kmod[0], kmod[1], kmod[2], kmod[3]); *(float4*)(q + 4096 + 4) = make_float4(kmod[4], kmod[5], kmod[6], kmod[7]);
                    *(float4*)(q + 6144) = make_float4(vm[0], vm[1], vm[2], vm[3]); *(float4*)(q + 6144 + 4) = make_float4(vm[4], vm[5], vm[6], vm[7]);
                    *(float4*)(q + 8192) = make_float4(av[0], av[1], av[2], av[3]); *(float4*)(q + 8192 + 4) = make_float4(av[4], av[5], av[6], av[7]);
                    *(float4*)(q + 10240) = make_float4(bv[0], bv[1], bv[2], bv[3]); *(float4*)(q + 10240 + 4) = make_float4(bv[4], bv[5], bv[6], bv[7]);
                    *(uint4*)(BON + (size_t)row * 512 + h * 64 + 8 * c8) = pack8(bo);
                }
            }
            __syncthreads();
        }
        {
            int row, nrow; bool nv; step_row(d, b, (NCH - 1) * 32 + 8 * pw + s8, row, nrow, nv);
            const float* yl = yls + ((NCH - 1) & 1) * 2048 + (8 * pw + s8) * 64 + 8 * c8;
            const float4 y0 = *(const float4*)yl, y1 = *(const float4*)(yl + 4);
            *(uint4*)(YO + (size_t)row * 512 + h * 64 + 8 * c8) = make_uint4(cvtpk(y0.x, y0.y), cvtpk(y0.z, y0.w), cvtpk(y1.x, y1.y), cvtpk(y1.z, y1.w));
        }
    }
    __syncthreads();
}

__device__ void phase_readout(const Params& p, int l) {
    unsigned char* ws = lnd(p.ws);
    const bf16_t* Y0 = (const bf16_t*)(ws + OFF_Y); const bf16_t* Y1 = Y0 + (size_t)TT * 512;
    const bf16_t* B0 = (const bf16_t*)(ws + OFF_BON); const bf16_t* B1 = B0 + (size_t)TT * 512;
    bf16_t* BR1 = (bf16_t*)(ws + OFF_BR + SZ_BR1);
    const float* lg = lnd(p.in[I_LNXG]) + l * 512; const float* lb = lnd(p.in[I_LNXB]) + l * 512;
    const size_t gt = (size_t)my_bid() * 512 + my_tid(), gn = (size_t)my_nb() * 512;
    for (size_t idx = gt; idx < (size_t)TT * 128; idx += gn) {
        const size_t off = idx * 4; const int c = (int)(off & 511);
        const uint2 ya = *(const uint2*)(Y0 + off), yb = *(const uint2*)(Y1 + off), ba = *(const uint2*)(B0 + off), bb = *(const uint2*)(B1 + off), gg = *(const uint2*)(BR1 + off);
        float y[4] = {bflo(ya.x) + bflo(yb.x), bfhi(ya.x) + bfhi(yb.x), bflo(ya.y) + bflo(yb.y), bfhi(ya.y) + bfhi(yb.y)};
        const float bon[4] = {bflo(ba.x) + bflo(bb.x), bfhi(ba.x) + bfhi(bb.x), bflo(ba.y) + bflo(bb.y), bfhi(ba.y) + bfhi(bb.y)};
        const float gt4[4] = {bflo(gg.x), bfhi(gg.x), bflo(gg.y), bfhi(gg.y)};
        const float mean = sum16(y[0] + y[1] + y[2] + y[3]) * (1.f / 64.f);
        float vs = 0.f;
#pragma unroll
        for (int e = 0; e < 4; ++e) { y[e] -= mean; vs += y[e] * y[e]; }
        const float rs = rsqrtf(sum16(vs) * (1.f / 64.f) + 64e-5f);
        float o[4];
#pragma unroll
        for (int e = 0; e < 4; ++e) o[e] = (y[e] * rs * lg[c + e] + lb[c + e] + bon[e]) * gt4[e];
        *(uint2*)(BR1 + off) = make_uint2(cvtpk(o[0], o[1]), cvtpk(o[2], o[3]));
    }
}

constexpr int NPH_LAYER = 12, NPHASE = 2 + NLAYER * NPH_LAYER;

__device__ void run_phase(const Params& p, int ph, unsigned char* smem) {
    unsigned char* ws = lnd(p.ws);
    float* lds = (float*)smem;
    const float* mod0 = (const float*)(ws + OFF_MOD);
    if (ph == 0) { prologue_mods(p, lds); __syncthreads(); convert_weights(p, 0, lds); return; }
    if (ph == 1) { rowwise(p, lnd(p.in[I_X]), lnd(p.in[I_CTX]), nullptr, nullptr, nullptr, nullptr, nullptr, 0, (bf16_t*)(ws + OFF_HX), lnd(p.in[I_NORMG]) + 0, mod0, 0, 1); return; }
    const int l = (ph - 2) / NPH_LAYER, st = (ph - 2) % NPH_LAYER;
    const float* modl = mod0 + (size_t)l * 9 * 6144;
    const float* ng = lnd(p.in[I_NORMG]) + (size_t)l * 4 * 1024;
    const float* xs_lat = l == 0 ? lnd(p.in[I_X]) : lnd(p.out); const float* xs_ctx = l == 0 ? lnd(p.in[I_CTX]) : (const float*)(ws + OFF_CTXRES);
    float* ctxres = (float*)(ws + OFF_CTXRES);
    const int G = my_nb(), c = my_bid();
    switch (st) {
    case 0: run_gemm(smem, (const bf16_t*)(ws + OFF_HX), 1024, (const bf16_t*)(ws + OFF_BTIN), NPROJ, 1024, 1 << 20, 0, FProj{ws}, G, c); break;
    case 1: phase_elem(p, l); break;
    case 2: phase_vt(p, lds); break;
    case 3: {
        const int nscan = G >= 192 ? 128 : G / 2;
        if (c < nscan) { for (int hd = c; hd < 128; hd += nscan) scan_head2(p, l, hd, smem); }
        else { phase_attn(p, l, lds, c - nscan, G - nscan);
               run_gemm(smem, (const bf16_t*)(ws + OFF_SLORA), 256, (const bf16_t*)(ws + OFF_BTG2), 512, 256, 1 << 20, 0, FPlain{(bf16_t*)(ws + OFF_BR + SZ_BR1), 512}, G - nscan, c - nscan); }
        break; }
    case 4: phase_readout(p, l);
            rowwise(p, xs_lat, xs_ctx, nullptr, nullptr, nullptr, nullptr, nullptr, 0, (bf16_t*)(ws + OFF_HXB), ng, modl, 0, 1); break;
    case 5: run_gemm(smem, (const bf16_t*)(ws + OFF_HXB), 1024, (const bf16_t*)(ws + OFF_BTIN) + (size_t)NPROJ * 1024, 3072, 1024, 1 << 20, 0, FSig{(bf16_t*)(ws + OFF_G), 3072}, G, c); break;
    case 6: run_gemm(smem, (const bf16_t*)(ws + OFF_BR), 512, (const bf16_t*)(ws + OFF_BTUP), 3072, 512, 4, SZ_BR1, FMulG{(bf16_t*)(ws + OFF_G), 3072}, G, c); break;
    case 7: run_gemm(smem, (const bf16_t*)(ws + OFF_G), 3072, (const bf16_t*)(ws + OFF_BTO3), 1024, 3072, 1 << 20, 0, FPlain{(bf16_t*)(ws + OFF_HX), 1024}, G, c); break;
    case 8: rowwise(p, xs_lat, xs_ctx, lnd(p.out), ctxres, (const bf16_t*)(ws + OFF_HX), ng + 1024, modl, 2, (bf16_t*)(ws + OFF_HX), ng + 2048, modl, 3, 4); break;
    case 9: run_gemm(smem, (const bf16_t*)(ws + OFF_HX), 1024, (const bf16_t*)(ws + OFF_BTF1), 2 * DFF, 1024, 1 << 20, 0, FSwiglu{(bf16_t*)(ws + OFF_H)}, G, c); break;
    case 10: run_gemm(smem, (const bf16_t*)(ws + OFF_H), DFF, (const bf16_t*)(ws + OFF_BTF2), 1024, DFF, 1 << 20, 0, FPlain{(bf16_t*)(ws + OFF_BR), 1024}, G, c); break;
    case 11:
        if (l + 1 < NLAYER) {
            rowwise(p, lnd(p.out), ctxres, lnd(p.out), ctxres, (const bf16_t*)(ws + OFF_BR), ng + 3072, modl, 5, (bf16_t*)(ws + OFF_HX), lnd(p.in[I_NORMG]) + (size_t)(l + 1) * 4 * 1024, modl + 9 * 6144, 0, 1);
            __syncthreads(); convert_weights(p, l + 1, lds);
        } else rowwise(p, lnd(p.out), ctxres, lnd(p.out), ctxres, (const bf16_t*)(ws + OFF_BR), ng + 3072, modl, 5, nullptr, nullptr, nullptr, 0, 0);
        break;
    }
}

__global__ void __launch_bounds__(512, 2) fwd_megakernel(Params p) {
    extern __shared__ __attribute__((aligned(16))) unsigned char smem[];
#ifndef PROBE_REP
#define PROBE_REP 0
#define PROBE_PH 0
#endif
    const int n_it = p.ph_hi + PROBE_REP;
    for (int it = p.ph_lo; it < n_it; ++it) {
        const int ph = it < p.ph_hi ? it : PROBE_PH;
        run_phase(p, ph, smem);
        if (it + 1 < n_it) { cg::this_grid().sync(); }
    }
}

extern "C" void kernel_launch(void* const* d_in, const int* in_sizes, int n_in, void* d_out, int out_size, void* d_ws, size_t ws_size, hipStream_t stream) {
    static int grid = 0;
    if (grid == 0) {
        if (n_in != 25 || ws_size < WS_END) { fprintf(stderr, "kernel_launch: need 25 inputs and %zu bytes of workspace (got %d, %zu)\n", (size_t)WS_END, n_in, ws_size); grid = -1; return; }
        int dev = 0, cus = 0, per_cu = 0;
        (void)hipGetDevice(&dev); (void)hipDeviceGetAttribute(&cus, hipDeviceAttributeMultiprocessorCount, dev);
        if (hipFuncSetAttribute((const void*)fwd_megakernel, hipFuncAttributeMaxDynamicSharedMemorySize, LDS_BYTES) != hipSuccess) { fprintf(stderr, "kernel_launch: hipFuncSetAttribute failed\n"); grid = -1; return; }
        if (hipOccupancyMaxActiveBlocksPerMultiprocessor(&per_cu, (const void*)fwd_megakernel, 512, LDS_BYTES) != hipSuccess || per_cu < 1) { fprintf(stderr, "kernel_launch: occupancy query gave %d\n", per_cu); per_cu = 1; }
        (void)hipGetLastError();
        grid = cus * 1;
    }
    if (grid < 0) return;
    Params p{};
    for (int i = 0; i < 25; ++i) p.in[i] = (const float*)d_in[i];
    p.out = (float*)d_out; p.ws = (unsigned char*)d_ws;
#if MULTI_LAUNCH
    for (int ph = 0; ph < NPHASE; ++ph) { p.ph_lo = ph; p.ph_hi = ph + 1; hipLaunchKernelGGL(fwd_megakernel, dim3(grid), dim3(512), LDS_BYTES, stream, p); }
#else
    p.ph_lo = 0; p.ph_hi = NPHASE;
    void* args[] = {&p};
    hipError_t e = hipLaunchCooperativeKernel((const void*)fwd_megakernel, dim3(grid), dim3(512), args, LDS_BYTES, stream);
    if (e != hipSuccess) fprintf(stderr, "cooperative launch failed: %s (grid %d)\n", hipGetErrorString(e), grid);
#endif
}
```

Baseline: 13.02 ms.

## Pre-swizzle attention K/V fragments, pipeline attention loads, split scan phase, new scan kernel

Attention K and V are written into MFMA-fragment-ordered buffers, so the attention wave loads contiguous 16-byte fragments and double-buffers them across the banded and context spans. The scan and attention phases, which previously shared the grid, are split into separate grid-wide phases, and a new scan_head3 kernel works on 256 units with MFMA LoRA projections. phase_elem and phase_vt are merged into one phase, and sigmoid and tanh now use the fast reciprocal. These changes target gather-heavy attention loads and poor overlap in the scan, at the cost of an extra grid barrier and reduced rcp precision.

```diff
diff --git a/kernel.hip b/kernel.hip
--- a/kernel.hip
+++ b/kernel.hip
@@ -31,7 +31,9 @@
 constexpr size_t SZ_BR1 = (size_t)TT * 512 * 2;
 constexpr size_t WS_END = OFF_BR + 3 * SZ_BR1;
 constexpr size_t OFF_BON = OFF_SCONV;
-constexpr size_t OFF_VT = OFF_SCONV + 2 * SZ_BR1;
+constexpr size_t OFF_KF = OFF_HX;
+constexpr size_t OFF_KFC = OFF_KF + (size_t)TL * 512 * 2;
+constexpr size_t OFF_VT = OFF_KFC + (size_t)TC * 512 * 2;
 constexpr size_t OFF_VTC = OFF_VT + (size_t)TL * 512 * 2;
 constexpr size_t OFF_Y = OFF_HX;
 constexpr size_t OFF_G = OFF_SCONV;
@@ -70,12 +72,12 @@
     return __uint_as_float(t[0]) + __uint_as_float(t[1]);
 }
 __device__ __forceinline__ float wave_sum(float x) { return xrow16_sum(sum16(x)); }
-template <class T> __device__ __forceinline__ T* lnd(T* q) { const unsigned long long v = (unsigned long long)q; unsigned lo = __builtin_amdgcn_readfirstlane((unsigned)v), hi = __builtin_amdgcn_readfirstlane((unsigned)(v >> 32)); asm volatile("" : "+s"(lo), "+s"(hi)); return (T*)(((unsigned long long)hi << 32) | lo); }
+template <class T> __device__ __forceinline__ T* lnd(T* q) { const unsigned long long v = (unsigned long long)q; unsigned lo = __builtin_amdgcn_readfirstlane((unsigned)v), hi = __builtin_amdgcn_readfirstlane((unsigned)(v >> 32)); asm volatile("" : "+s"(lo), "+s"(hi)); typedef __attribute__((address_space(1))) T* gp_t; return (T*)(gp_t)(((unsigned long long)hi << 32) | lo); }
 __device__ __forceinline__ int my_tid() { int t = threadIdx.x; asm volatile("" : "+v"(t)); return t; }
 __device__ __forceinline__ int my_bid() { int t = __builtin_amdgcn_readfirstlane(blockIdx.x); asm volatile("" : "+s"(t)); return t; }
 __device__ __forceinline__ int my_nb() { int t = __builtin_amdgcn_readfirstlane(gridDim.x); asm volatile("" : "+s"(t)); return t; }
-__device__ __forceinline__ float sigmoidf_(float x) { return 1.f / (1.f + __expf(-x)); }
-__device__ __forceinline__ float tanh_fast(float x) { return 1.f - 2.f / (1.f + __expf(2.f * x)); }
+__device__ __forceinline__ float sigmoidf_(float x) { return __builtin_amdgcn_rcpf(1.f + __expf(-x)); }
+__device__ __forceinline__ float tanh_fast(float x) { return 1.f - 2.f * __builtin_amdgcn_rcpf(1.f + __expf(2.f * x)); }
 
 namespace pg8 {
 #define PG8_LAS __attribute__((address_space(3)))
@@ -372,6 +374,7 @@
     bf16_t* SL = (bf16_t*)(ws + OFF_SLORA);
     bf16_t* BR0 = (bf16_t*)(ws + OFF_BR);
     bf16_t* BR2 = (bf16_t*)(ws + OFF_BR + 2 * SZ_BR1);
+    bf16_t* KF = (bf16_t*)(ws + OFF_KF); bf16_t* KFC = (bf16_t*)(ws + OFF_KFC);
     const float* cw = lnd(p.in[I_CONVW]) + (size_t)l * 3 * 512;
     const float* rope = (const float*)(ws + OFF_ROPE);
     const size_t gt = (size_t)my_bid() * 512 + my_tid(), gn = (size_t)my_nb() * 512;
@@ -405,8 +408,18 @@
         float x1[8], x2[8], o1[8], o2[8]; unpack8(*(const uint4*)src, x1); unpack8(*(const uint4*)(src + 16), x2);
 #pragma unroll
         for (int e = 0; e < 8; ++e) { o1[e] = x1[e] * cs[e] - x2[e] * sn[e]; o2[e] = x1[e] * sn[e] + x2[e] * cs[e]; }
-        bf16_t* dst = which == 0 ? BR2 + (size_t)row * 512 + head * 64 + part * 32 + sub * 8 : SA + (size_t)row * 1536 + off;
-        *(uint4*)dst = pack8(o1); *(uint4*)(dst + 16) = pack8(o2);
+        if (which == 0) { bf16_t* dst = BR2 + (size_t)row * 512 + head * 64 + part * 32 + sub * 8; *(uint4*)dst = pack8(o1); *(uint4*)(dst + 16) = pack8(o2); }
+        else {
+            const int bb = row >> 13, T = (t >> 2) & 1, r = t & 3, grp = t >> 3;
+            bf16_t* dst = KF + ((((size_t)(bb * 8 + head) * 4 + (T * 2 + part)) * 1024 + grp) * 16 + (r * 4 + sub)) * 8;
+            *(uint4*)dst = pack8(o1); *(uint4*)(dst + 16) = pack8(o2);
+        }
+    }
+    for (size_t idx = gt; idx < (size_t)TC * 64; idx += gn) {
+        const int rc = (int)(idx >> 6), ch = (int)(idx & 63);
+        const int head = ch >> 3, chunk = ch & 7, bb = rc >> 8, t = rc & 255, T = (t >> 2) & 1, r = t & 3, grp = t >> 3;
+        const uint4 v = *(const uint4*)(SA + (size_t)(TL + rc) * 1536 + 512 + head * 64 + chunk * 8);
+        *(uint4*)(KFC + ((((size_t)(bb * 8 + head) * 4 + (T * 2 + (chunk >> 2))) * 32 + grp) * 16 + (r * 4 + (chunk & 3))) * 8) = v;
     }
     for (size_t idx = gt; idx < (size_t)TT * 16; idx += gn) {
         const int row = (int)(idx >> 4), c8 = 128 + (int)(idx & 15) * 8;
@@ -426,8 +439,8 @@
     const int nlat = 8 * 8 * 128, nall = nlat + 8 * 8 * 4;
     for (int it = my_bid(); it < nall; it += my_nb()) {
         int b, h, t0, rowbase, tlen; bf16_t* dst;
-        if (it < nlat) { b = it >> 10; h = (it >> 7) & 7; t0 = (it & 127) * 64; rowbase = b * 8192 + t0; tlen = 8192; dst = VT + ((size_t)(b * 8 + h) * 64) * 8192 + t0; }
-        else { const int j = it - nlat; b = j >> 5; h = (j >> 2) & 7; t0 = (j & 3) * 64; rowbase = TL + b * 256 + t0; tlen = 256; dst = VTC + ((size_t)(b * 8 + h) * 64) * 256 + t0; }
+        if (it < nlat) { b = it >> 10; h = (it >> 7) & 7; t0 = (it & 127) * 64; rowbase = b * 8192 + t0; tlen = 8192; dst = VT + ((size_t)(b * 8 + h) * 4) * 1024 * 128 + (size_t)(t0 >> 3) * 128; }
+        else { const int j = it - nlat; b = j >> 5; h = (j >> 2) & 7; t0 = (j & 3) * 64; rowbase = TL + b * 256 + t0; tlen = 256; dst = VTC + ((size_t)(b * 8 + h) * 4) * 32 * 128 + (size_t)(t0 >> 3) * 128; }
         { const int tk = tid >> 3, d8 = (tid & 7) * 8;
           const uint4 u = *(const uint4*)(SA + (size_t)(rowbase + tk) * 1536 + 1024 + h * 64 + d8);
           bf16_t* tp = tile + tk * 66 + d8; ((unsigned*)tp)[0] = u.x; ((unsigned*)tp)[1] = u.y; ((unsigned*)tp)[2] = u.z; ((unsigned*)tp)[3] = u.w; }
@@ -436,87 +449,90 @@
           unsigned o[4];
 #pragma unroll
           for (int e = 0; e < 4; ++e) o[e] = (unsigned)tile[(k8 + 2 * e) * 66 + d] | ((unsigned)tile[(k8 + 2 * e + 1) * 66 + d] << 16);
-          *(uint4*)(dst + (size_t)d * tlen + k8) = make_uint4(o[0], o[1], o[2], o[3]); }
+          *(uint4*)(dst + ((size_t)(d >> 4) * (tlen >> 3) + (k8 >> 3)) * 128 + (d & 15) * 8) = make_uint4(o[0], o[1], o[2], o[3]); }
         __syncthreads();
     }
 }
 
+struct AttnCtx { const bf16_t* KF; const bf16_t* KFC; const bf16_t* VT; const bf16_t* VTC; int b, h, g4, ql, nband, row_start, c0; };
+__device__ __forceinline__ void attn_load(const AttnCtx& C, int sp, bf16x8 (&kf)[4], bf16x8 (&vf)[4]) {
+    const bf16_t* kp; const bf16_t* vp; size_t ps;
+    if (sp < C.nband) { const int g0 = ((C.row_start + sp) * 64 + C.c0) >> 3; kp = C.KF + (size_t)g0 * 128; vp = C.VT + (size_t)g0 * 128; ps = 1024 * 128; }
+    else { const int g0 = (sp - C.nband) * 4; kp = C.KFC + (size_t)g0 * 128; vp = C.VTC + (size_t)g0 * 128; ps = 32 * 128; }
+    const bf16_t* kq = kp + ((C.ql >> 2) * 16 + (C.ql & 3) * 4 + C.g4) * 8;
+    const bf16_t* vq = vp + (C.g4 * 16 + C.ql) * 8;
+#pragma unroll
+    for (int pl = 0; pl < 4; ++pl) { kf[pl] = *(const bf16x8*)(kq + pl * ps); vf[pl] = *(const bf16x8*)(vq + pl * ps); }
+}
+struct AttnState { float m_run, l_run; f32x4 O[4]; };
+__device__ __forceinline__ void attn_span(const AttnCtx& C, int sp, const bf16x8 (&kf)[4], const bf16x8 (&vf)[4], const bf16x8 (&qr)[2], const bf16x8 (&qp)[2],
+                                          const float* rb, int i, int qcol, int col_start, AttnState& st) {
+    const f32x4 zero4 = (f32x4){0.f, 0.f, 0.f, 0.f};
+    const bool band = sp < C.nband;
+    const bf16x8 q0 = band ? qr[0] : qp[0], q1 = band ? qr[1] : qp[1];
+    f32x4 s0 = __builtin_amdgcn_mfma_f32_16x16x32_bf16(kf[0], q0, zero4, 0, 0, 0); s0 = __builtin_amdgcn_mfma_f32_16x16x32_bf16(kf[1], q1, s0, 0, 0, 0);
+    f32x4 s1 = __builtin_amdgcn_mfma_f32_16x16x32_bf16(kf[2], q0, zero4, 0, 0, 0); s1 = __builtin_amdgcn_mfma_f32_16x16x32_bf16(kf[3], q1, s1, 0, 0, 0);
+    float sc[8]; float mx = -1e30f;
+    if (band) {
+        const int krow = C.row_start + sp; const float* rbr = rb + (krow - i + 7) * 31;
+#pragma unroll
+        for (int e = 0; e < 8; ++e) {
+            const int kc = C.c0 + 8 * C.g4 + e; const int dc = min(max(kc - qcol + 15, 0), 30);
+            const float raw = e < 4 ? s0[e & 3] : s1[e & 3];
+            const bool inw = kc >= col_start && kc < col_start + 16;
+            sc[e] = inw ? raw * 0.125f + rbr[dc] : -1e30f; mx = fmaxf(mx, sc[e]);
+        }
+    } else {
+#pragma unroll
+        for (int e = 0; e < 8; ++e) { sc[e] = (e < 4 ? s0[e & 3] : s1[e & 3]) * 0.125f; mx = fmaxf(mx, sc[e]); }
+    }
+    mx = xrow16_max(mx);
+    const float m_new = fmaxf(st.m_run, mx), alpha = __expf(st.m_run - m_new); st.m_run = m_new;
+    float ps = 0.f;
+#pragma unroll
+    for (int e = 0; e < 8; ++e) { sc[e] = __expf(sc[e] - m_new); ps += sc[e]; }
+    st.l_run = st.l_run * alpha + ps;
+    typedef unsigned u32x4 __attribute__((ext_vector_type(4)));
+    const u32x4 uu = {cvtpk(sc[0], sc[1]), cvtpk(sc[2], sc[3]), cvtpk(sc[4], sc[5]), cvtpk(sc[6], sc[7])};
+    const bf16x8 pf = __builtin_bit_cast(bf16x8, uu);
+#pragma unroll
+    for (int mt = 0; mt < 4; ++mt) { st.O[mt] *= alpha; st.O[mt] = __builtin_amdgcn_mfma_f32_16x16x32_bf16(vf[mt], pf, st.O[mt], 0, 0, 0); }
+}
 __device__ void attn_wave(const Params& p, const float* rpb_l  , bool is_ctx, int b, int h, int i, int g) {
     unsigned char* ws = lnd(p.ws);
+    AttnCtx C;
     const bf16_t* SA = (const bf16_t*)(ws + OFF_SATTN);
     bf16_t* BR2 = (bf16_t*)(ws + OFF_BR + 2 * SZ_BR1);
-    const bf16_t* VT = (const bf16_t*)(ws + OFF_VT) + ((size_t)(b * 8 + h) * 64) * 8192;
-    const bf16_t* VTC = (const bf16_t*)(ws + OFF_VTC) + ((size_t)(b * 8 + h) * 64) * 256;
-    const int lane = my_tid() & 63, ql = lane & 15, g4 = lane >> 4;
-    const int koff = 8 * (ql >> 2) + (ql & 3);
+    C.KF = (const bf16_t*)(ws + OFF_KF) + ((size_t)(b * 8 + h) * 4) * 1024 * 128;
+    C.KFC = (const bf16_t*)(ws + OFF_KFC) + ((size_t)(b * 8 + h) * 4) * 32 * 128;
+    C.VT = (const bf16_t*)(ws + OFF_VT) + ((size_t)(b * 8 + h) * 4) * 1024 * 128;
+    C.VTC = (const bf16_t*)(ws + OFF_VTC) + ((size_t)(b * 8 + h) * 4) * 32 * 128;
+    const int lane = my_tid() & 63;
+    C.b = b; C.h = h; C.ql = lane & 15; C.g4 = lane >> 4;
+    C.nband = is_ctx ? 0 : 8; C.row_start = min(max(i - 4, 0), 120); C.c0 = min(max(16 * g - 8, 0), 32);
     int rowq, qcol = 0;
-    if (is_ctx) rowq = TL + b * 256 + g * 16 + ql; else { qcol = g * 16 + ql; rowq = b * 8192 + i * 64 + qcol; }
+    if (is_ctx) rowq = TL + b * 256 + g * 16 + C.ql; else { qcol = g * 16 + C.ql; rowq = b * 8192 + i * 64 + qcol; }
+    const int col_start = min(max(qcol - 8, 0), 48);
     bf16x8 qp[2], qr[2];
-    qp[0] = *(const bf16x8*)(SA + (size_t)rowq * 1536 + h * 64 + g4 * 8); qp[1] = *(const bf16x8*)(SA + (size_t)rowq * 1536 + h * 64 + 32 + g4 * 8);
-    float m_run = -1e30f, l_run = 0.f;
-    f32x4 O[4];
-#pragma unroll
-    for (int mt = 0; mt < 4; ++mt) O[mt] = (f32x4){0.f, 0.f, 0.f, 0.f};
-    const f32x4 zero4 = (f32x4){0.f, 0.f, 0.f, 0.f};
-    if (!is_ctx) {
-        qr[0] = *(const bf16x8*)(BR2 + (size_t)rowq * 512 + h * 64 + g4 * 8); qr[1] = *(const bf16x8*)(BR2 + (size_t)rowq * 512 + h * 64 + 32 + g4 * 8);
-        const int row_start = min(max(i - 4, 0), 120), c0 = min(max(16 * g - 8, 0), 32), col_start = min(max(qcol - 8, 0), 48);
-        const float* rb = rpb_l + h * 465;
-        for (int r = 0; r < 8; ++r) {
-            const int krow = row_start + r, t0 = krow * 64 + c0;
-            const bf16_t* kp0 = SA + (size_t)(b * 8192 + t0 + koff) * 1536 + 512 + h * 64 + g4 * 8; const bf16_t* kp1 = kp0 + (size_t)4 * 1536;
-            const bf16x8 k00 = *(const bf16x8*)kp0, k01 = *(const bf16x8*)(kp0 + 32), k10 = *(const bf16x8*)kp1, k11 = *(const bf16x8*)(kp1 + 32);
-            bf16x8 vf[4];
-#pragma unroll
-            for (int mt = 0; mt < 4; ++mt) vf[mt] = *(const bf16x8*)(VT + (size_t)(mt * 16 + ql) * 8192 + t0 + 8 * g4);
-            f32x4 s0 = __builtin_amdgcn_mfma_f32_16x16x32_bf16(k00, qr[0], zero4, 0, 0, 0); s0 = __builtin_amdgcn_mfma_f32_16x16x32_bf16(k01, qr[1], s0, 0, 0, 0);
-            f32x4 s1 = __builtin_amdgcn_mfma_f32_16x16x32_bf16(k10, qr[0], zero4, 0, 0, 0); s1 = __builtin_amdgcn_mfma_f32_16x16x32_bf16(k11, qr[1], s1, 0, 0, 0);
-            const float* rbr = rb + (krow - i + 7) * 31;
-            float sc[8]; float mx = -1e30f;
-#pragma unroll
-            for (int e = 0; e < 8; ++e) {
-                const int kc = c0 + 8 * g4 + e; const int dc = min(max(kc - qcol + 15, 0), 30);
-                const float raw = e < 4 ? s0[e & 3] : s1[e & 3];
-                const bool inw = kc >= col_start && kc < col_start + 16;
-                sc[e] = inw ? raw * 0.125f + rbr[dc] : -1e30f; mx = fmaxf(mx, sc[e]);
-            }
-            mx = xrow16_max(mx);
-            const float m_new = fmaxf(m_run, mx), alpha = __expf(m_run - m_new); m_run = m_new;
-            float ps = 0.f;
-#pragma unroll
-            for (int e = 0; e < 8; ++e) { sc[e] = __expf(sc[e] - m_new); ps += sc[e]; }
-            l_run = l_run * alpha + ps;
-            bf16x8 pf; { const unsigned u0 = cvtpk(sc[0], sc[1]), u1 = cvtpk(sc[2], sc[3]), u2 = cvtpk(sc[4], sc[5]), u3 = cvtpk(sc[6], sc[7]);
-                typedef unsigned u32x4 __attribute__((ext_vector_type(4))); const u32x4 uu = {u0, u1, u2, u3}; pf = __builtin_bit_cast(bf16x8, uu); }
-#pragma unroll
-            for (int mt = 0; mt < 4; ++mt) { O[mt] *= alpha; O[mt] = __builtin_amdgcn_mfma_f32_16x16x32_bf16(vf[mt], pf, O[mt], 0, 0, 0); }
-        }
-    }
-    for (int sp = 0; sp < 8; ++sp) {
-        const bf16_t* kp0 = SA + (size_t)(TL + b * 256 + sp * 32 + koff) * 1536 + 512 + h * 64 + g4 * 8; const bf16_t* kp1 = kp0 + (size_t)4 * 1536;
-        const bf16x8 k00 = *(const bf16x8*)kp0, k01 = *(const bf16x8*)(kp0 + 32), k10 = *(const bf16x8*)kp1, k11 = *(const bf16x8*)(kp1 + 32);
-        bf16x8 vf[4];
-#pragma unroll
-        for (int mt = 0; mt < 4; ++mt) vf[mt] = *(const bf16x8*)(VTC + (size_t)(mt * 16 + ql) * 256 + sp * 32 + 8 * g4);
-        f32x4 s0 = __builtin_amdgcn_mfma_f32_16x16x32_bf16(k00, qp[0], zero4, 0, 0, 0); s0 = __builtin_amdgcn_mfma_f32_16x16x32_bf16(k01, qp[1], s0, 0, 0, 0);
-        f32x4 s1 = __builtin_amdgcn_mfma_f32_16x16x32_bf16(k10, qp[0], zero4, 0, 0, 0); s1 = __builtin_amdgcn_mfma_f32_16x16x32_bf16(k11, qp[1], s1, 0, 0, 0);
-        float sc[8]; float mx = -1e30f;
-#pragma unroll
-        for (int e = 0; e < 8; ++e) { sc[e] = (e < 4 ? s0[e & 3] : s1[e & 3]) * 0.125f; mx = fmaxf(mx, sc[e]); }
-        mx = xrow16_max(mx);
-        const float m_new = fmaxf(m_run, mx), alpha = __expf(m_run - m_new); m_run = m_new;
-        float ps = 0.f;
-#pragma unroll
-        for (int e = 0; e < 8; ++e) { sc[e] = __expf(sc[e] - m_new); ps += sc[e]; }
-        l_run = l_run * alpha + ps;
-        bf16x8 pf; { const unsigned u0 = cvtpk(sc[0], sc[1]), u1 = cvtpk(sc[2], sc[3]), u2 = cvtpk(sc[4], sc[5]), u3 = cvtpk(sc[6], sc[7]);
-            typedef unsigned u32x4 __attribute__((ext_vector_type(4))); const u32x4 uu = {u0, u1, u2, u3}; pf = __builtin_bit_cast(bf16x8, uu); }
-#pragma unroll
-        for (int mt = 0; mt < 4; ++mt) { O[mt] *= alpha; O[mt] = __builtin_amdgcn_mfma_f32_16x16x32_bf16(vf[mt], pf, O[mt], 0, 0, 0); }
-    }
-    const float inv = 1.f / xrow16_sum(l_run);
-#pragma unroll
-    for (int mt = 0; mt < 4; ++mt) st4bf(BR2 + (size_t)rowq * 512 + h * 64 + mt * 16 + 4 * g4, O[mt] * inv);
+    qp[0] = *(const bf16x8*)(SA + (size_t)rowq * 1536 + h * 64 + C.g4 * 8); qp[1] = *(const bf16x8*)(SA + (size_t)rowq * 1536 + h * 64 + 32 + C.g4 * 8);
+    if (!is_ctx) { qr[0] = *(const bf16x8*)(BR2 + (size_t)rowq * 512 + h * 64 + C.g4 * 8); qr[1] = *(const bf16x8*)(BR2 + (size_t)rowq * 512 + h * 64 + 32 + C.g4 * 8); }
+    else { qr[0] = qp[0]; qr[1] = qp[1]; }
+    AttnState st; st.m_run = -1e30f; st.l_run = 0.f;
+#pragma unroll
+    for (int mt = 0; mt < 4; ++mt) st.O[mt] = (f32x4){0.f, 0.f, 0.f, 0.f};
+    const float* rb = rpb_l + h * 465;
+    const int nsp = C.nband + 8;
+    bf16x8 kA[4], vA[4], kB[4], vB[4];
+    attn_load(C, 0, kA, vA);
+    for (int sp = 0; sp < nsp; sp += 2) {
+        attn_load(C, sp + 1, kB, vB);
+        attn_span(C, sp, kA, vA, qr, qp, rb, i, qcol, col_start, st);
+        if (sp + 2 < nsp) attn_load(C, sp + 2, kA, vA);
+        attn_span(C, sp + 1, kB, vB, qr, qp, rb, i, qcol, col_start, st);
+    }
+    const float inv = 1.f / xrow16_sum(st.l_run);
+#pragma unroll
+    for (int mt = 0; mt < 4; ++mt) st4bf(BR2 + (size_t)rowq * 512 + h * 64 + mt * 16 + 4 * C.g4, st.O[mt] * inv);
 }
 
 __device__ void phase_attn(const Params& p, int l, float* lds, int ab, int nab) {
@@ -648,7 +664,7 @@
 
 
 typedef float f32x2 __attribute__((ext_vector_type(2)));
-struct StepOps { f32x2 a[4], w[4], k[4], b[4], r[4]; float v0, v1; };
+struct StepOps { f32x2 a[4], w[4], k[4], b[4], r[4]; f32x2 vv; };
 __device__ __forceinline__ void ld_step(StepOps& X, const float* buf, int sl, int js, int i0) {
     const float* q = buf + sl * 64 + 8 * js;
     const float4 r0 = *(const float4*)(q), r1 = *(const float4*)(q + 4);
@@ -661,7 +677,7 @@
     X.k[0] = (f32x2){k0.x, k0.y}; X.k[1] = (f32x2){k0.z, k0.w}; X.k[2] = (f32x2){k1.x, k1.y}; X.k[3] = (f32x2){k1.z, k1.w};
     X.a[0] = (f32x2){a0.x, a0.y}; X.a[1] = (f32x2){a0.z, a0.w}; X.a[2] = (f32x2){a1.x, a1.y}; X.a[3] = (f32x2){a1.z, a1.w};
     X.b[0] = (f32x2){b0.x, b0.y}; X.b[1] = (f32x2){b0.z, b0.w}; X.b[2] = (f32x2){b1.x, b1.y}; X.b[3] = (f32x2){b1.z, b1.w};
-    X.v0 = buf[6144 + sl * 64 + i0]; X.v1 = buf[6144 + sl * 64 + i0 + 32];
+    X.vv = *(const f32x2*)(buf + 6144 + sl * 64 + 2 * i0);
 }
 __device__ __forceinline__ void do_step(const StepOps& X, f32x2 (&S0)[4], f32x2 (&S1)[4], float* yl, int sl, int js, int i0) {
     f32x2 t0 = S0[0] * X.a[0], t1 = S1[0] * X.a[0];
@@ -670,14 +686,14 @@
     const float sa0 = sum8(t0.x + t0.y), sa1 = sum8(t1.x + t1.y);
 #pragma unroll
     for (int e = 0; e < 4; ++e) {
-        const f32x2 u0 = X.b[e] * sa0 + X.k[e] * X.v0, u1 = X.b[e] * sa1 + X.k[e] * X.v1;
+        const f32x2 u0 = X.b[e] * sa0 + X.k[e] * X.vv.x, u1 = X.b[e] * sa1 + X.k[e] * X.vv.y;
         S0[e] = S0[e] * X.w[e] + u0; S1[e] = S1[e] * X.w[e] + u1;
     }
     f32x2 y0 = S0[0] * X.r[0], y1 = S1[0] * X.r[0];
 #pragma unroll
     for (int e = 1; e < 4; ++e) { y0 = S0[e] * X.r[e] + y0; y1 = S1[e] * X.r[e] + y1; }
     const float ys0 = sum8(y0.x + y0.y), ys1 = sum8(y1.x + y1.y);
-    if (js == 0) { yl[sl * 64 + i0] = ys0; yl[sl * 64 + i0 + 32] = ys1; }
+    yl[sl * 64 + i0] = ys0; yl[sl * 64 + i0 + 32] = ys1;
 }
 __device__ __forceinline__ void step_row(int d, int b, int s, int& row, int& nrow, bool& nv) {
     if (s < CTXL) { const int li = d ? (CTXL - 1 - s) : s; row = TL + b * CTXL + li; nv = d ? (li < CTXL - 1) : (li > 0); }
@@ -804,8 +820,7 @@
                     float dec[8], ag[8], kk[8], kmod[8], ss = 0.f, rk = 0.f;
 #pragma unroll
                     for (int e = 0; e < 8; ++e) { const int i = 8 * c8 + e;
-                        const float x = -(wl[e] + hp[i]); const float sp = fmaxf(x, 0.f) + __logf(1.f + __expf(-fabsf(x)));
-                        dec[e] = __expf(-__expf(-sp - 0.5f));
+                        dec[e] = __expf(-0.60653065971f * sigmoidf_(wl[e] + hp[i]));
                         ag[e] = sigmoidf_(al[e] + hp[64 + i]);
                         kk[e] = km[e] * hp[2 * 64 + i]; ss += kk[e] * kk[e];
                         kmod[e] = km[e] * (1.f + (ag[e] - 1.f) * hp[3 * 64 + i]);
@@ -819,7 +834,9 @@
                     *(float4*)(q) = make_float4(rm[0], rm[1], rm[2], rm[3]); *(float4*)(q + 4) = make_float4(rm[4], rm[5], rm[6], rm[7]);
                     *(float4*)(q + 2048) = make_float4(dec[0], dec[1], dec[2], dec[3]); *(float4*)(q + 2048 + 4) = make_float4(dec[4], dec[5], dec[6], dec[7]);
                     *(float4*)(q + 4096) = make_float4(kmod[0], kmod[1], kmod[2], kmod[3]); *(float4*)(q + 4096 + 4) = make_float4(kmod[4], kmod[5], kmod[6], kmod[7]);
-                    *(float4*)(q + 6144) = make_float4(vm[0], vm[1], vm[2], vm[3]); *(float4*)(q + 6144 + 4) = make_float4(vm[4], vm[5], vm[6], vm[7]);
+                    { float* qv = buf + 6144 + (8 * pw + s8) * 64 + 2 * ((8 * c8) & 31) + (c8 >> 2);
+#pragma unroll
+                      for (int e = 0; e < 8; ++e) qv[2 * e] = vm[e]; }
                     *(float4*)(q + 8192) = make_float4(av[0], av[1], av[2], av[3]); *(float4*)(q + 8192 + 4) = make_float4(av[4], av[5], av[6], av[7]);
                     *(float4*)(q + 10240) = make_float4(bv[0], bv[1], bv[2], bv[3]); *(float4*)(q + 10240 + 4) = make_float4(bv[4], bv[5], bv[6], bv[7]);
                     *(uint4*)(BON + (size_t)row * 512 + h * 64 + 8 * c8) = pack8(bo);
@@ -832,6 +849,224 @@
             const float* yl = yls + ((NCH - 1) & 1) * 2048 + (8 * pw + s8) * 64 + 8 * c8;
             const float4 y0 = *(const float4*)yl, y1 = *(const float4*)(yl + 4);
             *(uint4*)(YO + (size_t)row * 512 + h * 64 + 8 * c8) = make_uint4(cvtpk(y0.x, y0.y), cvtpk(y0.z, y0.w), cvtpk(y1.x, y1.y), cvtpk(y1.z, y1.w));
+        }
+    }
+    __syncthreads();
+}
+
+
+struct StepOps3 { f32x2 a[4], q[4], w[4], k[4], b[4]; float v; f32x2 sc; };
+constexpr int SBUF = 12288 + 64;
+__device__ __forceinline__ void ld_step3(StepOps3& X, const float* buf, int sl, int js, int irow) {
+    const float* q = buf + sl * 64 + 8 * js;
+    const float4 q0 = *(const float4*)(q), q1 = *(const float4*)(q + 4);
+    const float4 w0 = *(const float4*)(q + 2048), w1 = *(const float4*)(q + 2048 + 4);
+    const float4 k0 = *(const float4*)(q + 4096), k1 = *(const float4*)(q + 4096 + 4);
+    const float4 a0 = *(const float4*)(q + 8192), a1 = *(const float4*)(q + 8192 + 4);
+    const float4 b0 = *(const float4*)(q + 10240), b1 = *(const float4*)(q + 10240 + 4);
+    X.q[0] = (f32x2){q0.x, q0.y}; X.q[1] = (f32x2){q0.z, q0.w}; X.q[2] = (f32x2){q1.x, q1.y}; X.q[3] = (f32x2){q1.z, q1.w};
+    X.w[0] = (f32x2){w0.x, w0.y}; X.w[1] = (f32x2){w0.z, w0.w}; X.w[2] = (f32x2){w1.x, w1.y}; X.w[3] = (f32x2){w1.z, w1.w};
+    X.k[0] = (f32x2){k0.x, k0.y}; X.k[1] = (f32x2){k0.z, k0.w}; X.k[2] = (f32x2){k1.x, k1.y}; X.k[3] = (f32x2){k1.z, k1.w};
+    X.a[0] = (f32x2){a0.x, a0.y}; X.a[1] = (f32x2){a0.z, a0.w}; X.a[2] = (f32x2){a1.x, a1.y}; X.a[3] = (f32x2){a1.z, a1.w};
+    X.b[0] = (f32x2){b0.x, b0.y}; X.b[1] = (f32x2){b0.z, b0.w}; X.b[2] = (f32x2){b1.x, b1.y}; X.b[3] = (f32x2){b1.z, b1.w};
+    X.v = buf[6144 + sl * 64 + irow];
+    X.sc = *(const f32x2*)(buf + 12288 + 2 * sl);
+}
+__device__ __forceinline__ void do_step3(const StepOps3& X, f32x2 (&S)[4], float* yl, int sl, int i0) {
+    f32x2 t0 = S[0] * X.a[0], t1 = S[2] * X.a[2], u0 = S[0] * X.q[0], u1 = S[2] * X.q[2];
+    t0 = S[1] * X.a[1] + t0; t1 = S[3] * X.a[3] + t1; u0 = S[1] * X.q[1] + u0; u1 = S[3] * X.q[3] + u1;
+    t0 = t0 + t1; u0 = u0 + u1;
+    f32x2 pre[4];
+#pragma unroll
+    for (int e = 0; e < 4; ++e) pre[e] = S[e] * X.w[e] + X.k[e] * X.v;
+    const float sa = sum8(t0.x + t0.y), yq = sum8(u0.x + u0.y);
+#pragma unroll
+    for (int e = 0; e < 4; ++e) S[e] = X.b[e] * sa + pre[e];
+    yl[sl * 32 + i0] = yq + sa * X.sc.x + X.v * X.sc.y;
+}
+struct RawStep { f32x4 q0, q1, w0, w1, k0, k1, a0, a1, b0, b1; float v; f32x2 sc; };
+__device__ __forceinline__ void ld_rawstep(RawStep& R, unsigned aq, unsigned av, unsigned asc) {
+    asm volatile("ds_read_b128 %0, %1" : "=v"(R.q0) : "v"(aq));
+    asm volatile("ds_read_b128 %0, %1 offset:16" : "=v"(R.q1) : "v"(aq));
+    asm volatile("ds_read_b128 %0, %1 offset:8192" : "=v"(R.w0) : "v"(aq));
+    asm volatile("ds_read_b128 %0, %1 offset:8208" : "=v"(R.w1) : "v"(aq));
+    asm volatile("ds_read_b128 %0, %1 offset:16384" : "=v"(R.k0) : "v"(aq));
+    asm volatile("ds_read_b128 %0, %1 offset:16400" : "=v"(R.k1) : "v"(aq));
+    asm volatile("ds_read_b128 %0, %1 offset:32768" : "=v"(R.a0) : "v"(aq));
+    asm volatile("ds_read_b128 %0, %1 offset:32784" : "=v"(R.a1) : "v"(aq));
+    asm volatile("ds_read_b128 %0, %1 offset:40960" : "=v"(R.b0) : "v"(aq));
+    asm volatile("ds_read_b128 %0, %1 offset:40976" : "=v"(R.b1) : "v"(aq));
+    asm volatile("ds_read_b32 %0, %1" : "=v"(R.v) : "v"(av));
+    asm volatile("ds_read_b64 %0, %1" : "=v"(R.sc) : "v"(asc));
+}
+__device__ __forceinline__ void wait_rawstep(RawStep& R) {
+    asm volatile("s_waitcnt lgkmcnt(12)" : "+v"(R.q0), "+v"(R.q1), "+v"(R.w0), "+v"(R.w1), "+v"(R.k0), "+v"(R.k1), "+v"(R.a0), "+v"(R.a1), "+v"(R.b0), "+v"(R.b1), "+v"(R.v), "+v"(R.sc));
+}
+__device__ __forceinline__ void cvt_rawstep(const RawStep& R, StepOps3& X) {
+    X.q[0] = (f32x2){R.q0[0], R.q0[1]}; X.q[1] = (f32x2){R.q0[2], R.q0[3]}; X.q[2] = (f32x2){R.q1[0], R.q1[1]}; X.q[3] = (f32x2){R.q1[2], R.q1[3]};
+    X.w[0] = (f32x2){R.w0[0], R.w0[1]}; X.w[1] = (f32x2){R.w0[2], R.w0[3]}; X.w[2] = (f32x2){R.w1[0], R.w1[1]}; X.w[3] = (f32x2){R.w1[2], R.w1[3]};
+    X.k[0] = (f32x2){R.k0[0], R.k0[1]}; X.k[1] = (f32x2){R.k0[2], R.k0[3]}; X.k[2] = (f32x2){R.k1[0], R.k1[1]}; X.k[3] = (f32x2){R.k1[2], R.k1[3]};
+    X.a[0] = (f32x2){R.a0[0], R.a0[1]}; X.a[1] = (f32x2){R.a0[2], R.a0[3]}; X.a[2] = (f32x2){R.a1[0], R.a1[1]}; X.a[3] = (f32x2){R.a1[2], R.a1[3]};
+    X.b[0] = (f32x2){R.b0[0], R.b0[1]}; X.b[1] = (f32x2){R.b0[2], R.b0[3]}; X.b[2] = (f32x2){R.b1[0], R.b1[1]}; X.b[3] = (f32x2){R.b1[2], R.b1[3]};
+    X.v = R.v; X.sc = R.sc;
+}
+struct RawIn { uint4 lw, la, lwn, lan, r0, k0, v0, r1, k1, v1; int row; };
+__device__ __forceinline__ void load_raw(RawIn& R, const bf16_t* SR, const bf16_t* SL, int d, int b, int h, int s, int c8) {
+    int row, nrow; bool nv; step_row(d, b, s, row, nrow, nv);
+    const int nr = nv ? nrow : row; const unsigned m = nv ? 0xffffffffu : 0u;
+    const bf16_t* pl = SL + (size_t)row * 256 + 8 * c8; const bf16_t* pln = SL + (size_t)nr * 256 + 8 * c8;
+    R.lw = *(const uint4*)pl; R.la = *(const uint4*)(pl + 64);
+    R.lwn = *(const uint4*)pln; R.lan = *(const uint4*)(pln + 64);
+    const bf16_t* pr = SR + (size_t)row * 1536 + h * 64 + 8 * c8; const bf16_t* pn = SR + (size_t)nr * 1536 + h * 64 + 8 * c8;
+    R.r0 = *(const uint4*)pr; R.k0 = *(const uint4*)(pr + 512); R.v0 = *(const uint4*)(pr + 1024);
+    R.r1 = *(const uint4*)pn; R.k1 = *(const uint4*)(pn + 512); R.v1 = *(const uint4*)(pn + 1024);
+    R.lwn.x &= m; R.lwn.y &= m; R.lwn.z &= m; R.lwn.w &= m; R.lan.x &= m; R.lan.y &= m; R.lan.z &= m; R.lan.w &= m;
+    R.r1.x &= m; R.r1.y &= m; R.r1.z &= m; R.r1.w &= m; R.k1.x &= m; R.k1.y &= m; R.k1.z &= m; R.k1.w &= m; R.v1.x &= m; R.v1.y &= m; R.v1.z &= m; R.v1.w &= m;
+    R.row = row;
+}
+template <int MODE> __device__ void scan_head3(const Params& p, int l, int item, unsigned char* smem) {
+    unsigned char* ws = lnd(p.ws);
+    const bf16_t* SR = (const bf16_t*)(ws + OFF_SRKV);
+    const bf16_t* SL = (const bf16_t*)(ws + OFF_SLORA);
+    const int tid = my_tid();
+    const int wv = __builtin_amdgcn_readfirstlane(tid >> 6), lane = tid & 63;
+    const int hd = item >> 1, half = item & 1;
+    const int d = hd >> 6, b = (hd >> 3) & 7, h = hd & 7;
+    bf16_t* BON = (bf16_t*)(ws + OFF_BON) + (size_t)d * TT * 512;
+    bf16_t* YO = (bf16_t*)(ws + OFF_Y) + (size_t)d * TT * 512;
+    float* bufs = (float*)smem;
+    float* yls = bufs + 2 * SBUF;
+    unsigned char* pscr = smem + (2 * SBUF + 2048) * 4;
+    float* hp = (float*)(pscr + 4 * 6144);
+    constexpr int NCH = (CTXL + SEQ) / 32;
+    __syncthreads();
+    if (tid < 64) {
+        const float* mu = lnd(p.in[I_MU]) + (size_t)(l * 2 + d) * 1664;
+        hp[0 * 64 + tid] = lnd(p.in[I_W0])[(l * 2 + d) * 512 + h * 64 + tid];
+        hp[1 * 64 + tid] = lnd(p.in[I_A0])[(l * 2 + d) * 512 + h * 64 + tid];
+        hp[2 * 64 + tid] = lnd(p.in[I_KK])[l * 512 + h * 64 + tid];
+        hp[3 * 64 + tid] = lnd(p.in[I_KA])[l * 512 + h * 64 + tid];
+        hp[4 * 64 + tid] = lnd(p.in[I_RK])[(l * 8 + h) * 64 + tid];
+        hp[5 * 64 + tid] = mu[h * 64 + tid];
+        hp[6 * 64 + tid] = mu[512 + h * 64 + tid];
+        hp[7 * 64 + tid] = mu[1024 + h * 64 + tid];
+        hp[8 * 64 + tid] = mu[1536 + tid];
+        hp[9 * 64 + tid] = mu[1600 + tid];
+    }
+    __syncthreads();
+    if (wv < 4) {
+        const int js = lane & 7, i0 = wv * 8 + (lane >> 3), irow = 32 * half + i0;
+        f32x2 S[4];
+#pragma unroll
+        for (int e = 0; e < 4; ++e) S[e] = (f32x2){0.f, 0.f};
+        __syncthreads();
+        for (int c = 0; c < NCH; ++c) {
+            const float* buf = bufs + (c & 1) * SBUF; float* yl = yls + (c & 1) * 1024;
+            if (MODE != 2) {
+            const unsigned lb = (unsigned)(size_t)(PG8_LAS const float*)buf;
+            const unsigned aq = lb + 32u * js, av = lb + 6144u * 4u + 4u * irow, asc = lb + 12288u * 4u;
+            RawStep R0, R1; StepOps3 X;
+            ld_rawstep(R0, aq, av, asc);
+            for (int sl = 0; sl < 32; sl += 2) {
+                ld_rawstep(R1, aq + 256u * (sl + 1), av + 256u * (sl + 1), asc + 8u * (sl + 1)); __builtin_amdgcn_sched_barrier(0);
+                wait_rawstep(R0); cvt_rawstep(R0, X); do_step3(X, S, yl, sl, i0); __builtin_amdgcn_sched_barrier(0);
+                const int s2 = min(sl + 2, 31);
+                ld_rawstep(R0, aq + 256u * s2, av + 256u * s2, asc + 8u * s2); __builtin_amdgcn_sched_barrier(0);
+                wait_rawstep(R1); cvt_rawstep(R1, X); do_step3(X, S, yl, sl + 1, i0); __builtin_amdgcn_sched_barrier(0);
+            }
+            asm volatile("s_waitcnt lgkmcnt(0)" ::: "memory");
+            }
+            __syncthreads();
+        }
+    } else {
+        const int pw = wv - 4, s8 = lane >> 3, c8 = lane & 7, ql = lane & 15, g4 = lane >> 4;
+        bf16_t* tlb = (bf16_t*)(pscr + pw * 6144); bf16_t* lmb = tlb + 512; float* wlf = (float*)(tlb + 1024); float* alf = wlf + 512;
+        bf16x8 bw[4][2], ba[4][2];
+        {
+            const float* w2 = lnd(p.in[I_W2]) + (size_t)(l * 2 + d) * 64 * 512 + h * 64; const float* a2 = lnd(p.in[I_A2]) + (size_t)(l * 2 + d) * 64 * 512 + h * 64;
+#pragma unroll
+            for (int nt = 0; nt < 4; ++nt)
+#pragma unroll
+                for (int ks = 0; ks < 2; ++ks) {
+                    float fw[8], fa[8];
+#pragma unroll
+                    for (int jj = 0; jj < 8; ++jj) { const int j = ks * 32 + 8 * g4 + jj; fw[jj] = w2[j * 512 + nt * 16 + ql]; fa[jj] = a2[j * 512 + nt * 16 + ql]; }
+                    const uint4 uw = pack8(fw), ua = pack8(fa);
+                    bw[nt][ks] = __builtin_bit_cast(bf16x8, uw); ba[nt][ks] = __builtin_bit_cast(bf16x8, ua);
+                }
+        }
+        const f32x4 zero4 = (f32x4){0.f, 0.f, 0.f, 0.f};
+        RawIn RC; load_raw(RC, SR, SL, d, b, h, 8 * pw + s8, c8);
+        for (int c = -1; c <= NCH; ++c) {
+            if (c > 0 && (c8 >> 2) == half) {
+                int row, nrow; bool nv; step_row(d, b, (c - 1) * 32 + 8 * pw + s8, row, nrow, nv);
+                const float* yl = yls + ((c - 1) & 1) * 1024 + (8 * pw + s8) * 32 + 8 * (c8 & 3);
+                const float4 y0 = *(const float4*)yl, y1 = *(const float4*)(yl + 4);
+                *(uint4*)(YO + (size_t)row * 512 + h * 64 + 8 * c8) = make_uint4(cvtpk(y0.x, y0.y), cvtpk(y0.z, y0.w), cvtpk(y1.x, y1.y), cvtpk(y1.z, y1.w));
+            }
+            if (c == NCH) break;
+            if (c + 1 < NCH && (MODE != 1 || c < 1)) {
+                float* buf = bufs + ((c + 1) & 1) * SBUF;
+                RawIn RN = RC;
+                if (c + 2 < NCH) load_raw(RN, SR, SL, d, b, h, (c + 2) * 32 + 8 * pw + s8, c8);
+                const int row = RC.row;
+                float rm[8], km[8], vm[8];
+                {
+                    const uint4 lw = RC.lw, la = RC.la, lwn = RC.lwn, lan = RC.lan, r0 = RC.r0, k0 = RC.k0, v0 = RC.v0, r1 = RC.r1, k1 = RC.k1, v1 = RC.v1;
+                    float lwm[8], lam8[8];
+                    mix8(lw, lwn, hp + 8 * 64 + 8 * c8, lwm); mix8(la, lan, hp + 9 * 64 + 8 * c8, lam8);
+#pragma unroll
+                    for (int e = 0; e < 8; ++e) lwm[e] = tanh_fast(lwm[e]);
+                    *(uint4*)(tlb + s8 * 64 + 8 * c8) = pack8(lwm); *(uint4*)(lmb + s8 * 64 + 8 * c8) = pack8(lam8);
+                    mix8(r0, r1, hp + 5 * 64 + 8 * c8, rm); mix8(k0, k1, hp + 6 * 64 + 8 * c8, km); mix8(v0, v1, hp + 7 * 64 + 8 * c8, vm);
+                }
+                asm volatile("s_waitcnt lgkmcnt(0)" ::: "memory");
+                {
+                    const bf16x8 aw0 = *(const bf16x8*)(tlb + (ql & 7) * 64 + 8 * g4), aw1 = *(const bf16x8*)(tlb + (ql & 7) * 64 + 32 + 8 * g4);
+                    const bf16x8 aa0 = *(const bf16x8*)(lmb + (ql & 7) * 64 + 8 * g4), aa1 = *(const bf16x8*)(lmb + (ql & 7) * 64 + 32 + 8 * g4);
+#pragma unroll
+                    for (int nt = 0; nt < 4; ++nt) {
+                        f32x4 cw = __builtin_amdgcn_mfma_f32_16x16x32_bf16(aw0, bw[nt][0], zero4, 0, 0, 0); cw = __builtin_amdgcn_mfma_f32_16x16x32_bf16(aw1, bw[nt][1], cw, 0, 0, 0);
+                        f32x4 ca = __builtin_amdgcn_mfma_f32_16x16x32_bf16(aa0, ba[nt][0], zero4, 0, 0, 0); ca = __builtin_amdgcn_mfma_f32_16x16x32_bf16(aa1, ba[nt][1], ca, 0, 0, 0);
+                        if (g4 < 2) {
+#pragma unroll
+                            for (int v = 0; v < 4; ++v) { wlf[(4 * g4 + v) * 64 + nt * 16 + ql] = cw[v]; alf[(4 * g4 + v) * 64 + nt * 16 + ql] = ca[v]; }
+                        }
+                    }
+                }
+                asm volatile("s_waitcnt lgkmcnt(0)" ::: "memory");
+                {
+                    float wl[8], al[8];
+                    { const float4 x0 = *(const float4*)(wlf + s8 * 64 + 8 * c8), x1 = *(const float4*)(wlf + s8 * 64 + 8 * c8 + 4), y0 = *(const float4*)(alf + s8 * 64 + 8 * c8), y1 = *(const float4*)(alf + s8 * 64 + 8 * c8 + 4);
+                      wl[0] = x0.x; wl[1] = x0.y; wl[2] = x0.z; wl[3] = x0.w; wl[4] = x1.x; wl[5] = x1.y; wl[6] = x1.z; wl[7] = x1.w;
+                      al[0] = y0.x; al[1] = y0.y; al[2] = y0.z; al[3] = y0.w; al[4] = y1.x; al[5] = y1.y; al[6] = y1.z; al[7] = y1.w; }
+                    float dec[8], ag[8], kk[8], kmod[8], ss = 0.f, rk = 0.f, kr = 0.f;
+#pragma unroll
+                    for (int e = 0; e < 8; ++e) { const int i = 8 * c8 + e;
+                        dec[e] = __expf(-0.60653065971f * sigmoidf_(wl[e] + hp[i]));
+                        ag[e] = sigmoidf_(al[e] + hp[64 + i]);
+                        kk[e] = km[e] * hp[2 * 64 + i]; ss += kk[e] * kk[e];
+                        kmod[e] = km[e] * (1.f + (ag[e] - 1.f) * hp[3 * 64 + i]);
+                        rk += rm[e] * kmod[e] * hp[4 * 64 + i]; kr += rm[e] * kmod[e]; }
+                    ss = sum8(ss); rk = sum8(rk); kr = sum8(kr);
+                    const float rn = rsqrtf(fmaxf(ss, 1e-24f));
+                    float av[8], bv[8], bo[8], wr[8], br = 0.f;
+#pragma unroll
+                    for (int e = 0; e < 8; ++e) { kk[e] *= rn; av[e] = -kk[e]; bv[e] = kk[e] * ag[e]; bo[e] = rk * vm[e]; wr[e] = dec[e] * rm[e]; br += bv[e] * rm[e]; }
+                    br = sum8(br);
+                    float* q = buf + (8 * pw + s8) * 64 + 8 * c8;
+                    *(float4*)(q) = make_float4(wr[0], wr[1], wr[2], wr[3]); *(float4*)(q + 4) = make_float4(wr[4], wr[5], wr[6], wr[7]);
+                    *(float4*)(q + 2048) = make_float4(dec[0], dec[1], dec[2], dec[3]); *(float4*)(q + 2048 + 4) = make_float4(dec[4], dec[5], dec[6], dec[7]);
+                    *(float4*)(q + 4096) = make_float4(kmod[0], kmod[1], kmod[2], kmod[3]); *(float4*)(q + 4096 + 4) = make_float4(kmod[4], kmod[5], kmod[6], kmod[7]);
+                    *(float4*)(q + 6144) = make_float4(vm[0], vm[1], vm[2], vm[3]); *(float4*)(q + 6144 + 4) = make_float4(vm[4], vm[5], vm[6], vm[7]);
+                    *(float4*)(q + 8192) = make_float4(av[0], av[1], av[2], av[3]); *(float4*)(q + 8192 + 4) = make_float4(av[4], av[5], av[6], av[7]);
+                    *(float4*)(q + 10240) = make_float4(bv[0], bv[1], bv[2], bv[3]); *(float4*)(q + 10240 + 4) = make_float4(bv[4], bv[5], bv[6], bv[7]);
+                    if (c8 == 0) *(f32x2*)(buf + 12288 + 2 * (8 * pw + s8)) = (f32x2){br, kr};
+                    if (half == 0) *(uint4*)(BON + (size_t)row * 512 + h * 64 + 8 * c8) = pack8(bo);
+                }
+                RC = RN;
+            }
+            __syncthreads();
         }
     }
     __syncthreads();
@@ -870,7 +1105,11 @@
     const float* mod0 = (const float*)(ws + OFF_MOD);
     if (ph == 0) { prologue_mods(p, lds); __syncthreads(); convert_weights(p, 0, lds); return; }
     if (ph == 1) { rowwise(p, lnd(p.in[I_X]), lnd(p.in[I_CTX]), nullptr, nullptr, nullptr, nullptr, nullptr, 0, (bf16_t*)(ws + OFF_HX), lnd(p.in[I_NORMG]) + 0, mod0, 0, 1); return; }
-    const int l = (ph - 2) / NPH_LAYER, st = (ph - 2) % NPH_LAYER;
+#ifdef PROBE_MODE
+    if (ph >= 100) { for (int it = my_bid(); it < 256; it += my_nb()) scan_head3<PROBE_MODE>(p, 1, it, smem); return; }
+#endif
+    const int l = (ph - 2) / NPH_LAYER, sq = (ph - 2) % NPH_LAYER;
+    const int st = sq < 2 ? sq : (sq == 2 ? 3 : (sq == 3 ? 12 : sq));
     const float* modl = mod0 + (size_t)l * 9 * 6144;
     const float* ng = lnd(p.in[I_NORMG]) + (size_t)l * 4 * 1024;
     const float* xs_lat = l == 0 ? lnd(p.in[I_X]) : lnd(p.out); const float* xs_ctx = l == 0 ? lnd(p.in[I_CTX]) : (const float*)(ws + OFF_CTXRES);
@@ -878,14 +1117,10 @@
     const int G = my_nb(), c = my_bid();
     switch (st) {
     case 0: run_gemm(smem, (const bf16_t*)(ws + OFF_HX), 1024, (const bf16_t*)(ws + OFF_BTIN), NPROJ, 1024, 1 << 20, 0, FProj{ws}, G, c); break;
-    case 1: phase_elem(p, l); break;
-    case 2: phase_vt(p, lds); break;
-    case 3: {
-        const int nscan = G >= 192 ? 128 : G / 2;
-        if (c < nscan) { for (int hd = c; hd < 128; hd += nscan) scan_head2(p, l, hd, smem); }
-        else { phase_attn(p, l, lds, c - nscan, G - nscan);
-               run_gemm(smem, (const bf16_t*)(ws + OFF_SLORA), 256, (const bf16_t*)(ws + OFF_BTG2), 512, 256, 1 << 20, 0, FPlain{(bf16_t*)(ws + OFF_BR + SZ_BR1), 512}, G - nscan, c - nscan); }
-        break; }
+    case 1: phase_elem(p, l); phase_vt(p, lds); break;
+    case 3: phase_attn(p, l, lds, c, G);
+            run_gemm(smem, (const bf16_t*)(ws + OFF_SLORA), 256, (const bf16_t*)(ws + OFF_BTG2), 512, 256, 1 << 20, 0, FPlain{(bf16_t*)(ws + OFF_BR + SZ_BR1), 512}, G, c); break;
+    case 12: for (int it = c; it < 256; it += G) scan_head3<0>(p, l, it, smem); break;
     case 4: phase_readout(p, l);
             rowwise(p, xs_lat, xs_ctx, nullptr, nullptr, nullptr, nullptr, nullptr, 0, (bf16_t*)(ws + OFF_HXB), ng, modl, 0, 1); break;
     case 5: run_gemm(smem, (const bf16_t*)(ws + OFF_HXB), 1024, (const bf16_t*)(ws + OFF_BTIN) + (size_t)NPROJ * 1024, 3072, 1024, 1 << 20, 0, FSig{(bf16_t*)(ws + OFF_G), 3072}, G, c); break;
```

Result: faster. 12.31 ms (-5.5%).
